# Performance work log

Hardware: AMD Instinct MI355X
Metric: run time of the kernel (lower is better)

The kernel has to match this reference:

```python
"""Two-layer hybrid streaming encoder trunk: one inference step for two request groups sharing the same weights.

Layer i even: half-step SwiGLU -> [multi-scale causal pooling mixer (A) | differential attention with T5 bias (B)]
  as parallel head groups of one combined input projection and one output projection -> half-step SwiGLU
  -> sigmoid-gated per-layer input embedding.
Layer i odd: half-step SwiGLU -> HGRN2 gated linear recurrence with state expansion (C) -> half-step SwiGLU
  -> sigmoid-gated per-layer input embedding.
Every sub-layer is DeepNorm post-normalised: x <- LayerNorm(ALPHA * x + f(x)).
Token mixing is chunk-causal (CHUNK frames); pooling and the recurrence are per-frame causal.

Inputs
  x_prompt     (BATCH, SEQ, D_MODEL)             first SEQ frames of new streams, positions 0..SEQ-1
  x_sample     (DEC_BATCH, DEC_SEQ, D_MODEL)     next frames, positions PAST_LEN..PAST_LEN+DEC_SEQ-1
  cache_diff_k (N_EVEN, DEC_BATCH, PAST_LEN, DA_HEADS, 2*DA_HALF)   keys, [k1 | k2] per head
  cache_diff_v (N_EVEN, DEC_BATCH, PAST_LEN, DA_HEADS, DA_VDIM)
  state_pool   (N_EVEN, DEC_BATCH, POOL_HIST, POOL_WIDTH)  last 15 pooling-input rows
  state_hgrn   (N_ODD, DEC_BATCH, HG_HEADS, HG_DK, HG_DV)  recurrent matrix state
  p_prompt     (DEPTH, BATCH, SEQ, PLE_DIM), p_sample (DEPTH, DEC_BATCH, DEC_SEQ, PLE_DIM)
  weights as built in setup_inputs()
Output tuple
  y_prompt        (BATCH, SEQ, D_MODEL)
  y_sample        (DEC_BATCH, DEC_SEQ, D_MODEL)
  new_k_prompt    (N_EVEN, BATCH, SEQ, DA_HEADS, 2*DA_HALF)
  new_v_prompt    (N_EVEN, BATCH, SEQ, DA_HEADS, DA_VDIM)
  new_k_sample    (N_EVEN, DEC_BATCH, DEC_SEQ, DA_HEADS, 2*DA_HALF)
  new_v_sample    (N_EVEN, DEC_BATCH, DEC_SEQ, DA_HEADS, DA_VDIM)
  new_pool_prompt (N_EVEN, BATCH, POOL_HIST, POOL_WIDTH)
  new_pool_sample (N_EVEN, DEC_BATCH, POOL_HIST, POOL_WIDTH)
  new_hgrn_prompt (N_ODD, BATCH, HG_HEADS, HG_DK, HG_DV)
  new_hgrn_sample (N_ODD, DEC_BATCH, HG_HEADS, HG_DK, HG_DV)
"""
import math
import jax, jax.numpy as jnp
from jax import lax

D_MODEL = 2048
BATCH = 16
SEQ = 2048
DEPTH = 2
DEC_BATCH = 32
DEC_SEQ = 64
PAST_LEN = 2048

CHUNK = 64
PLE_DIM = 256
D_FF = 5632
N_EVEN = (DEPTH + 1) // 2
N_ODD = DEPTH // 2
POOL_WINDOWS = (2, 4, 8, 16)
POOL_WIDTH = D_MODEL // 4
POOL_GROUP_DIM = POOL_WIDTH // len(POOL_WINDOWS)
POOL_HIST = max(POOL_WINDOWS) - 1
DA_VDIM = 128
DA_HALF = DA_VDIM // 2
DA_WIDTH = D_MODEL - POOL_WIDTH
DA_HEADS = DA_WIDTH // DA_VDIM
N_BUCKETS = 32
MAX_DISTANCE = 128
IN_EVEN = POOL_WIDTH + 3 * DA_WIDTH
HG_DK = 128
HG_DV = 128
HG_WIDTH = D_MODEL
HG_HEADS = HG_WIDTH // HG_DK
IN_ODD = 4 * HG_WIDTH
REC_BLOCK = 16
ALPHA = (2 * DEPTH) ** 0.25
BETA = (8 * DEPTH) ** -0.25
EPS = 1e-5
NEG = -1e30


def layer_norm(x, g, b):
    xf = x.astype(jnp.float32)
    mu = jnp.mean(xf, axis=-1, keepdims=True)
    var = jnp.mean(jnp.square(xf - mu), axis=-1, keepdims=True)
    y = (xf - mu) * lax.rsqrt(var + EPS) * g.astype(jnp.float32) + b.astype(jnp.float32)
    return y.astype(x.dtype)


def rms_norm(x, g):
    xf = x.astype(jnp.float32)
    return xf * lax.rsqrt(jnp.mean(jnp.square(xf), axis=-1, keepdims=True) + EPS) * g.astype(jnp.float32)


def swiglu(x, wg, wu, wd):
    return (jax.nn.silu(x @ wg) * (x @ wu)) @ wd


def t5_bucket(rel):
    nb = N_BUCKETS // 2
    max_exact = nb // 2
    n = jnp.abs(rel)
    nf = jnp.maximum(n, 1).astype(jnp.float32)
    large = max_exact + (jnp.log(nf / max_exact) / math.log(MAX_DISTANCE / max_exact)
                         * (nb - max_exact)).astype(jnp.int32)
    large = jnp.minimum(large, nb - 1)
    return jnp.where(rel > 0, nb, 0) + jnp.where(n < max_exact, n, large)


def pool_mixer(u, hist, start_pos, w_grp, scale):
    B, L, _ = u.shape
    full = jnp.concatenate([hist, u], axis=1).astype(jnp.float32)
    cs = jnp.cumsum(full, axis=1)
    cs = jnp.concatenate([jnp.zeros_like(cs[:, :1]), cs], axis=1)
    pos = start_pos + jnp.arange(L)
    outs = []
    for g, w in enumerate(POOL_WINDOWS):
        sl = slice(g * POOL_GROUP_DIM, (g + 1) * POOL_GROUP_DIM)
        s = cs[:, POOL_HIST + 1:POOL_HIST + 1 + L, sl] - cs[:, POOL_HIST + 1 - w:POOL_HIST + 1 - w + L, sl]
        cnt = jnp.minimum(pos + 1, w).astype(jnp.float32)[None, :, None]
        outs.append(s / cnt - full[:, POOL_HIST:, sl])
    pooled = jnp.stack(outs, axis=2)
    y = jnp.einsum('blgc,gcd->blgd', pooled, w_grp.astype(jnp.float32)).reshape(B, L, POOL_WIDTH)
    y = y * scale.astype(jnp.float32)
    return y.astype(u.dtype), full[:, -POOL_HIST:].astype(u.dtype)


def diff_attention(q1, q2, k1, k2, v, q_pos, k_pos, rel_bias, lam):
    B, Lq, H, _ = q1.shape
    bq = 128 if Lq % 128 == 0 else Lq
    nb = Lq // bq
    scale = DA_HALF ** -0.5
    k_chunk = k_pos // CHUNK

    def blocks(t):
        return t.reshape(B, nb, bq, *t.shape[2:]).swapaxes(0, 1)

    def one(args):
        qb1, qb2, qp = args
        rel = k_pos[None, :] - qp[:, None]
        bias = rel_bias[t5_bucket(rel)].transpose(2, 0, 1).astype(jnp.float32)
        mask = k_chunk[None, :] <= (qp // CHUNK)[:, None]

        def probs(qb, k):
            s = jnp.einsum('bqhd,bkhd->bhqk', qb, k).astype(jnp.float32) * scale + bias
            return jax.nn.softmax(jnp.where(mask, s, NEG), axis=-1)

        a = probs(qb1, k1) - lam * probs(qb2, k2)
        return jnp.einsum('bhqk,bkhe->bqhe', a.astype(v.dtype), v)

    o = lax.map(one, (blocks(q1), blocks(q2), q_pos.reshape(nb, bq)))
    return o.swapaxes(0, 1).reshape(B, Lq, H, v.shape[-1])


def even_mixer(x, k_cache, v_cache, pool_hist, layer_idx, w_in, w_out, pool_w, pool_scale,
               lam_q1, lam_k1, lam_q2, lam_k2, norm_g, rel_bias):
    B, L, _ = x.shape
    h = x @ w_in
    u = h[..., :POOL_WIDTH]
    q = h[..., POOL_WIDTH:POOL_WIDTH + DA_WIDTH].reshape(B, L, DA_HEADS, 2 * DA_HALF)
    k = h[..., POOL_WIDTH + DA_WIDTH:POOL_WIDTH + 2 * DA_WIDTH].reshape(B, L, DA_HEADS, 2 * DA_HALF)
    v = h[..., POOL_WIDTH + 2 * DA_WIDTH:].reshape(B, L, DA_HEADS, DA_VDIM)
    past = k_cache.shape[1]
    pool_out, new_hist = pool_mixer(u, pool_hist, past, pool_w, pool_scale)
    k_all = jnp.concatenate([k_cache, k], axis=1)
    v_all = jnp.concatenate([v_cache, v], axis=1)
    q_pos = past + jnp.arange(L, dtype=jnp.int32)
    k_pos = jnp.arange(past + L, dtype=jnp.int32)
    lam_init = 0.8 - 0.6 * math.exp(-0.3 * layer_idx)
    f32 = jnp.float32
    lam = (jnp.exp(jnp.sum(lam_q1.astype(f32) * lam_k1.astype(f32)))
           - jnp.exp(jnp.sum(lam_q2.astype(f32) * lam_k2.astype(f32))) + lam_init)
    o = diff_attention(q[..., :DA_HALF], q[..., DA_HALF:], k_all[..., :DA_HALF], k_all[..., DA_HALF:],
                       v_all, q_pos, k_pos, rel_bias, lam)
    o = (rms_norm(o, norm_g) * (1.0 - lam_init)).reshape(B, L, DA_WIDTH).astype(x.dtype)
    mix = jnp.concatenate([pool_out, o], axis=-1) @ w_out
    return mix, k, v, new_hist


def hgrn_scan(q, k, v, log_f, s0):
    B, L, H, DK = q.shape
    DV = v.shape[-1]
    blk = max(d for d in range(1, REC_BLOCK + 1) if L % d == 0)
    n = L // blk
    causal = jnp.tril(jnp.ones((blk, blk), bool))[None, :, :, None, None]

    def blocks(t):
        return t.reshape(B, n, blk, H, t.shape[-1]).swapaxes(0, 1)

    def step(S, inp):
        qc, kc, vc, gc = inp
        b = jnp.cumsum(gc, axis=1)
        o_inter = jnp.einsum('bthd,bhde->bthe', qc * jnp.exp(b), S)
        dec = jnp.exp(jnp.where(causal, b[:, :, None] - b[:, None, :], -jnp.inf))
        A = jnp.einsum('btshd,bshd->bhts', qc[:, :, None] * dec, kc)
        o_intra = jnp.einsum('bhts,bshe->bthe', A, vc)
        b_last = b[:, -1]
        S = (jnp.exp(b_last)[..., None] * S
             + jnp.einsum('bshd,bshe->bhde', kc * jnp.exp(b_last[:, None] - b), vc))
        return S, o_inter + o_intra

    S, o = lax.scan(step, s0, (blocks(q), blocks(k), blocks(v), blocks(log_f)))
    return o.swapaxes(0, 1).reshape(B, L, H, DV), S


def odd_mixer(x, s0, w_in, w_out, norm_g, lb):
    B, L, _ = x.shape
    f32 = jnp.float32
    h = (x @ w_in).reshape(B, L, 4, HG_HEADS, HG_DK)
    q = jax.nn.silu(h[:, :, 0].astype(f32))
    z = h[:, :, 1].astype(f32)
    inp = h[:, :, 2].astype(f32)
    gate = jax.nn.silu(h[:, :, 3].astype(f32))
    lb = lb.reshape(HG_HEADS, HG_DK)
    log_1mlb = jnp.log1p(-lb)
    log_f = jnp.logaddexp(jnp.log(lb), log_1mlb + jax.nn.log_sigmoid(z))
    k = jnp.exp(log_1mlb + jax.nn.log_sigmoid(-z))
    o, S = hgrn_scan(q, k, inp, log_f, s0.astype(f32))
    o = (rms_norm(o, norm_g) * gate).reshape(B, L, HG_WIDTH).astype(x.dtype)
    return o @ w_out, S.astype(x.dtype)


def trunk(x, p, k_cache, v_cache, pool_hist, hg_state, ln_g, ln_b, w_ffn_gate, w_ffn_up, w_ffn_down,
          w_ple_gate, w_ple_up, w_in_even, w_out_even, pool_w, pool_scale, lam_q1, lam_k1, lam_q2, lam_k2,
          diff_norm_g, rel_bias, w_in_odd, w_out_odd, hgrn_norm_g, lb_all):
    new_k, new_v, new_pool, new_s = [], [], [], []
    for i in range(DEPTH):
        x = layer_norm(ALPHA * x + 0.5 * swiglu(x, w_ffn_gate[i, 0], w_ffn_up[i, 0], w_ffn_down[i, 0]),
                       ln_g[i, 0], ln_b[i, 0])
        if i % 2 == 0:
            e = i // 2
            mix, k, v, ph = even_mixer(x, k_cache[e], v_cache[e], pool_hist[e], i, w_in_even[e], w_out_even[e],
                                       pool_w[e], pool_scale[e], lam_q1[e], lam_k1[e], lam_q2[e], lam_k2[e],
                                       diff_norm_g[e], rel_bias)
            new_k.append(k)
            new_v.append(v)
            new_pool.append(ph)
        else:
            o = i // 2
            mix, s = odd_mixer(x, hg_state[o], w_in_odd[o], w_out_odd[o], hgrn_norm_g[o], lb_all[i])
            new_s.append(s)
        x = layer_norm(ALPHA * x + mix, ln_g[i, 1], ln_b[i, 1])
        x = layer_norm(ALPHA * x + 0.5 * swiglu(x, w_ffn_gate[i, 1], w_ffn_up[i, 1], w_ffn_down[i, 1]),
                       ln_g[i, 2], ln_b[i, 2])
        x = x + jax.nn.sigmoid(x @ w_ple_gate[i]) * (p[i] @ w_ple_up[i])
    return x, jnp.stack(new_k), jnp.stack(new_v), jnp.stack(new_pool), jnp.stack(new_s)


def setup_inputs(seed: int = 0) -> dict:
    key = jax.random.key(seed)
    ks = iter(jax.random.split(key, 40))

    def nrm(shape, scale):
        return jax.random.normal(next(ks), shape, jnp.float32) * scale

    D = D_MODEL
    return {
        'x_prompt': nrm((BATCH, SEQ, D), 1.0),
        'x_sample': nrm((DEC_BATCH, DEC_SEQ, D), 1.0),
        'cache_diff_k': nrm((N_EVEN, DEC_BATCH, PAST_LEN, DA_HEADS, 2 * DA_HALF), 1.0),
        'cache_diff_v': nrm((N_EVEN, DEC_BATCH, PAST_LEN, DA_HEADS, DA_VDIM), 1.0),
        'state_pool': nrm((N_EVEN, DEC_BATCH, POOL_HIST, POOL_WIDTH), 1.0),
        'state_hgrn': nrm((N_ODD, DEC_BATCH, HG_HEADS, HG_DK, HG_DV), 0.5),
        'p_prompt': nrm((DEPTH, BATCH, SEQ, PLE_DIM), 1.0),
        'p_sample': nrm((DEPTH, DEC_BATCH, DEC_SEQ, PLE_DIM), 1.0),
        'ln_g': 1.0 + nrm((DEPTH, 3, D), 0.05),
        'ln_b': nrm((DEPTH, 3, D), 0.02),
        'w_ffn_gate': nrm((DEPTH, 2, D, D_FF), D ** -0.5),
        'w_ffn_up': nrm((DEPTH, 2, D, D_FF), D ** -0.5),
        'w_ffn_down': nrm((DEPTH, 2, D_FF, D), D_FF ** -0.5 * BETA),
        'w_ple_gate': nrm((DEPTH, D, D), D ** -0.5),
        'w_ple_up': nrm((DEPTH, PLE_DIM, D), PLE_DIM ** -0.5),
        'w_in_even': nrm((N_EVEN, D, IN_EVEN), D ** -0.5),
        'w_out_even': nrm((N_EVEN, POOL_WIDTH + DA_WIDTH, D), (POOL_WIDTH + DA_WIDTH) ** -0.5 * BETA),
        'pool_w': nrm((N_EVEN, len(POOL_WINDOWS), POOL_GROUP_DIM, POOL_GROUP_DIM), POOL_GROUP_DIM ** -0.5),
        'pool_scale': 1.0 + nrm((N_EVEN, POOL_WIDTH), 0.1),
        'lam_q1': nrm((N_EVEN, DA_HALF), 0.1),
        'lam_k1': nrm((N_EVEN, DA_HALF), 0.1),
        'lam_q2': nrm((N_EVEN, DA_HALF), 0.1),
        'lam_k2': nrm((N_EVEN, DA_HALF), 0.1),
        'diff_norm_g': 1.0 + nrm((N_EVEN, DA_VDIM), 0.05),
        'rel_bias': nrm((N_BUCKETS, DA_HEADS), 0.5),
        'w_in_odd': nrm((N_ODD, D, IN_ODD), D ** -0.5),
        'w_out_odd': nrm((N_ODD, HG_WIDTH, D), HG_WIDTH ** -0.5 * BETA),
        'hgrn_norm_g': 1.0 + nrm((N_ODD, HG_DV), 0.05),
        'hgrn_lb_logits': nrm((DEPTH, HG_WIDTH), 0.5),
    }


def reference(x_prompt, x_sample, cache_diff_k, cache_diff_v, state_pool, state_hgrn, p_prompt, p_sample,
              ln_g, ln_b, w_ffn_gate, w_ffn_up, w_ffn_down, w_ple_gate, w_ple_up, w_in_even, w_out_even,
              pool_w, pool_scale, lam_q1, lam_k1, lam_q2, lam_k2, diff_norm_g, rel_bias, w_in_odd, w_out_odd,
              hgrn_norm_g, hgrn_lb_logits):
    lbp = jax.nn.softmax(hgrn_lb_logits.astype(jnp.float32), axis=0)
    lb_all = jnp.cumsum(lbp, axis=0) - lbp[0]
    weights = (ln_g, ln_b, w_ffn_gate, w_ffn_up, w_ffn_down, w_ple_gate, w_ple_up, w_in_even, w_out_even,
               pool_w, pool_scale, lam_q1, lam_k1, lam_q2, lam_k2, diff_norm_g, rel_bias, w_in_odd, w_out_odd,
               hgrn_norm_g, lb_all)
    B = x_prompt.shape[0]
    dt = x_prompt.dtype
    empty_k = jnp.zeros((N_EVEN, B, 0, DA_HEADS, 2 * DA_HALF), dt)
    empty_v = jnp.zeros((N_EVEN, B, 0, DA_HEADS, DA_VDIM), dt)
    zero_pool = jnp.zeros((N_EVEN, B, POOL_HIST, POOL_WIDTH), dt)
    zero_s = jnp.zeros((N_ODD, B, HG_HEADS, HG_DK, HG_DV), dt)
    y_prompt, k_p, v_p, pool_p, s_p = trunk(x_prompt, p_prompt, empty_k, empty_v, zero_pool, zero_s, *weights)
    y_sample, k_s, v_s, pool_s, s_s = trunk(x_sample, p_sample, cache_diff_k, cache_diff_v, state_pool,
                                            state_hgrn, *weights)
    return (y_prompt, y_sample, k_p, v_p, k_s, v_s, pool_p, pool_s, s_p, s_s)
```

## Files before the change

kernel.hip:

```cpp
#include <hip/hip_runtime.h>
#include <cstdio>
#include <cstdint>

#ifndef MK_ONE_LAUNCH
#define MK_ONE_LAUNCH 1
#endif

#define LAS __attribute__((address_space(3)))
#define GAS __attribute__((address_space(1)))
typedef unsigned short bf16_t;
typedef short bf16x8 __attribute__((ext_vector_type(8)));
typedef short s16x4 __attribute__((ext_vector_type(4)));
typedef float f32x2 __attribute__((ext_vector_type(2)));
typedef float f32x4 __attribute__((ext_vector_type(4)));
typedef float f32x16 __attribute__((ext_vector_type(16)));
typedef unsigned u32x2 __attribute__((ext_vector_type(2)));
typedef unsigned u32x4 __attribute__((ext_vector_type(4)));

constexpr int D = 2048, FF = 5632, MP = 32768, MS = 2048, M = MP + MS, SEQ = 2048, DSEQ = 64, NB_P = 16, NB_S = 32, PAST = 2048;
constexpr int PLE = 256, POOLW = 512, DAW = 1536, NH = 12, HD = 128, IN_EVEN = 5120, IN_ODD = 8192, HGH = 16;
constexpr float ALPHA = 1.4142135623730951f, LN_EPS = 1e-5f, LOG2E = 1.4426950408889634f;
constexpr float QSCALE = 0.125f * LOG2E;
constexpr float LAM_INIT = 0.2f;

constexpr size_t MiB = 1u << 20;
constexpr size_t WS_CTL = 0, CTL_ZERO_BYTES = 1 * MiB;
constexpr size_t WS_TAB = 1 * MiB;
constexpr size_t TAB_BIAS = 0;
constexpr size_t TAB_LB = 16384;
constexpr size_t TAB_PWT = 65536;
constexpr size_t WS_WGU = 2 * MiB;
constexpr size_t WS_WD = WS_WGU + 176 * MiB;
constexpr size_t WS_WINE = WS_WD + 88 * MiB;
constexpr size_t WS_WOUTE = WS_WINE + 20 * MiB;
constexpr size_t WS_WINO = WS_WOUTE + 8 * MiB;
constexpr size_t WS_WOUTO = WS_WINO + 32 * MiB;
constexpr size_t WS_WPG = WS_WOUTO + 8 * MiB;
constexpr size_t WS_WPU = WS_WPG + 16 * MiB;
constexpr size_t WS_X = WS_WPU + 2 * MiB;
constexpr size_t WS_XB = WS_X + 272 * MiB;
constexpr size_t WS_PB = WS_XB + 136 * MiB;
constexpr size_t WS_R = WS_PB + 34 * MiB;
constexpr size_t WS_H = WS_R;
constexpr size_t WS_PU = WS_R;
constexpr size_t WS_U = WS_R;
constexpr size_t WS_QB = WS_U + 68 * MiB;
constexpr size_t WS_KB = WS_QB + 102 * MiB;
constexpr size_t WS_VB = WS_KB + 96 * MiB;
constexpr size_t WS_MIX = WS_R + 816 * MiB;
constexpr size_t WS_Q2 = WS_R;
constexpr size_t WS_KK = WS_Q2 + 136 * MiB;
constexpr size_t WS_VV = WS_KK + 136 * MiB;
constexpr size_t WS_GG = WS_VV + 136 * MiB;
constexpr size_t WS_FD = WS_GG + 136 * MiB;
static_assert(WS_FD + 272 * MiB == WS_MIX && WS_VB + 96 * MiB <= WS_MIX && WS_H + 374 * MiB <= WS_MIX, "overlay map");
constexpr size_t WS_END = WS_MIX + 136 * MiB;

constexpr int CW_BAR = 4096;
constexpr int CW_QATT = 64;

constexpr int LDS_BYTES = 147456;
constexpr int LDS_ATAB = 131072;
constexpr int LDS_MISC = 139264;

__device__ __forceinline__ unsigned cvt_pk_bf16(float lo, float hi) { unsigned r; asm volatile("v_cvt_pk_bf16_f32 %0, %1, %2" : "=v"(r) : "v"(lo), "v"(hi)); return r; }
__device__ __forceinline__ float bf2f(unsigned short b) { return __builtin_bit_cast(float, (unsigned)b << 16); }
__device__ __forceinline__ float bflo(unsigned w) { return __builtin_bit_cast(float, w << 16); }
__device__ __forceinline__ float bfhi(unsigned w) { return __builtin_bit_cast(float, w & 0xffff0000u); }
__device__ __forceinline__ float fast_exp2(float x) { return __builtin_amdgcn_exp2f(x); }
__device__ __forceinline__ float fast_rcp(float x) { return __builtin_amdgcn_rcpf(x); }
__device__ __forceinline__ float sigmoidf_(float x) { return fast_rcp(1.f + fast_exp2(-x * LOG2E)); }
__device__ __forceinline__ float wave_sum(float v) {
#pragma unroll
    for (int o = 1; o < 64; o <<= 1) v += __shfl_xor(v, o);
    return v;
}
#define LDS_WAIT() asm volatile("s_waitcnt lgkmcnt(0)" ::: "memory")
#define VM_WAIT() asm volatile("s_waitcnt vmcnt(0)" ::: "memory")

namespace pg8 {
constexpr int BM = 256, BK = 64, HALF = 128, HTB = HALF * BK * 2, STAGE_BYTES = 8 * HTB, NXCD = 8, WGM = 8;
__host__ __device__ __forceinline__ int lds_byte(int r, int c) { const int st = (r >> 4) * 2 + (c >> 5), rr = r & 15, cc = c & 31, ob = rr * 64 + cc * 2; return st * 1024 + (ob ^ (((ob >> 9) & 1) << 5)); }
__host__ __device__ __forceinline__ void stage_rc(int b, int& R, int& C) { const int st = b / 1024, sb = b % 1024, swz = sb ^ (((sb >> 9) & 1) << 5); R = (st >> 1) * 16 + swz / 64; C = (st & 1) * 32 + (swz % 64) / 2; }
__host__ __device__ __forceinline__ int perm32(int rho) { const int n = rho >> 4, i = rho & 15; return 8 * (i >> 2) + 4 * n + (i & 3); }
struct Unit { int pm, pn; };
struct Gemm { const bf16_t* A; const bf16_t* Bt; int M, N, K; };
struct StaticOrder {
    int nM, nN, nwg, G, c;
    __host__ __device__ void init(int M_, int N_, int G_, int c_) { nM = M_ / BM; nN = N_ / BM; nwg = nM * nN; G = G_; c = c_; }
    __host__ __device__ bool next(int i, Unit& u) const {
        const long L = (long)i * G + c; if (L >= nwg) return false;
        int wgid = (int)L; { const int q = nwg / NXCD, r = nwg % NXCD, xcd = wgid % NXCD, off = wgid / NXCD; wgid = (xcd < r ? xcd * (q + 1) : r * (q + 1) + (xcd - r) * q) + off; }
        const int nig = WGM * nN, gid = wgid / nig, fm = gid * WGM, gsz = (nM - fm) < WGM ? (nM - fm) : WGM;
        u.pm = fm + ((wgid % nig) % gsz); u.pn = (wgid % nig) / gsz; return true;
    }
    __device__ __forceinline__ void a_ready(const Unit&) const {}
    __device__ __forceinline__ void done(const Unit&) const {}
};

template <class Epi, class Sched, bool ALIGN_EPI = false, bool SP2 = false>
__device__ __forceinline__ void gemm_phase(LAS unsigned char* lds, const Gemm g, const Sched& S, const Epi& E) {
    int tid = threadIdx.x; asm volatile("" : "+v"(tid));
    const int wid = __builtin_amdgcn_readfirstlane(tid >> 6), lane = tid & 63, wr = wid >> 2, wc = wid & 3, fr = lane & 15, fq = lane >> 4;
    int K = g.K; asm volatile("" : "+s"(K));
    const int nt = K / BK;
    unsigned voffA[2], voffB[2];
#pragma unroll
    for (int i = 0; i < 2; ++i) { int R, C; stage_rc(tid * 16 + i * 8192, R, C); const int Rb = Epi::PERM ? ((R & ~31) + perm32(R & 31)) : R;
        voffA[i] = (unsigned)(R * K + C) * 2u; voffB[i] = (unsigned)(Rb * K + C) * 2u; }
    const size_t kstep = (size_t)(BK * 2);
    const size_t hstep = (size_t)HALF * K * 2;
    const size_t tstep = 2 * hstep;
    const unsigned ldsw = (unsigned)wid * 1024u;
    const int aoff = lds_byte(wr * 64 + fr, fq * 8), boff = lds_byte(wc * 32 + fr, fq * 8);
#define PG8_SA(b, h) (((b) * 2 + (h)) * HTB)
#define PG8_SB(b, h) ((4 + (b) * 2 + (h)) * HTB)
#define PG8_STAGE(bufoff, gbase, voff) do { _Pragma("unroll") for (int _i = 0; _i < 2; ++_i) \
        __builtin_amdgcn_global_load_lds((const unsigned*)((const char*)(gbase) + (voff)[_i]), (LAS unsigned*)(lds + (bufoff) + ldsw + _i * 8192), 16, 0, 0); } while (0)
#define PG8_LDA(dst, b, h) do { _Pragma("unroll") for (int m = 0; m < 4; ++m) _Pragma("unroll") for (int k = 0; k < 2; ++k) dst[m][k] = *(const LAS bf16x8*)(lds + PG8_SA(b, h) + aoff + m * 2048 + k * 1024); } while (0)
#define PG8_LDB(dst, b, h) do { _Pragma("unroll") for (int n = 0; n < 2; ++n) _Pragma("unroll") for (int k = 0; k < 2; ++k) dst[n][k] = *(const LAS bf16x8*)(lds + PG8_SB(b, h) + boff + n * 2048 + k * 1024); } while (0)
#define PG8_MMA(ai, bj, At, Bt) do { __builtin_amdgcn_s_setprio(1); _Pragma("unroll") for (int m = 0; m < 4; ++m) _Pragma("unroll") for (int n = 0; n < 2; ++n) _Pragma("unroll") for (int k = 0; k < 2; ++k) \
        acc[ai][bj][m][n] = __builtin_amdgcn_mfma_f32_16x16x32_bf16(Bt[n][k], At[m][k], acc[ai][bj][m][n], 0, 0, 0); __builtin_amdgcn_s_setprio(0); } while (0)
#define PG8_WAIT_V(n) asm volatile("s_waitcnt vmcnt(" #n ")" ::: "memory")
#define PG8_WAIT_L(n) asm volatile("s_waitcnt lgkmcnt(" #n ")" ::: "memory")
#define PG8_BAR __builtin_amdgcn_s_barrier()
#define PG8_SCHED __builtin_amdgcn_sched_barrier(0)
    Unit cur, nxt; int ui = 0;
    if (!S.next(0, cur)) return;
    f32x4 acc[2][2][4][2];
#pragma unroll
    for (int a = 0; a < 2; ++a)
#pragma unroll
        for (int b = 0; b < 2; ++b)
#pragma unroll
            for (int m = 0; m < 4; ++m)
#pragma unroll
                for (int n = 0; n < 2; ++n) acc[a][b][m][n] = (f32x4){0.f, 0.f, 0.f, 0.f};
    bf16x8 At[4][2], B0[2][2], B1[2][2];
    const char* cA = (const char*)g.A + (size_t)cur.pm * tstep; const char* cB = (const char*)g.Bt + (size_t)cur.pn * tstep;
    S.a_ready(cur);
    if constexpr (SP2) {
        PG8_STAGE(PG8_SB(0, 0), cB, voffB); PG8_STAGE(PG8_SB(0, 1), cB + hstep, voffB); PG8_STAGE(PG8_SA(0, 0), cA, voffA); PG8_STAGE(PG8_SA(0, 1), cA + hstep, voffA);
        if (wr == 1) PG8_BAR;
        PG8_WAIT_V(2); PG8_BAR;
        PG8_STAGE(PG8_SB(1, 0), cB + kstep, voffB); PG8_STAGE(PG8_SA(1, 0), cA + kstep, voffA); PG8_STAGE(PG8_SB(1, 1), cB + hstep + kstep, voffB);
        PG8_WAIT_V(6); PG8_BAR;
    } else {
        PG8_STAGE(PG8_SB(0, 0), cB, voffB); PG8_STAGE(PG8_SA(0, 0), cA, voffA); PG8_STAGE(PG8_SB(0, 1), cB + hstep, voffB); PG8_STAGE(PG8_SA(0, 1), cA + hstep, voffA);
        if (wr == 1) PG8_BAR;
        PG8_WAIT_V(4); PG8_BAR;
        PG8_STAGE(PG8_SB(1, 0), cB + kstep, voffB); PG8_STAGE(PG8_SA(1, 0), cA + kstep, voffA); PG8_STAGE(PG8_SB(1, 1), cB + hstep + kstep, voffB);
        PG8_WAIT_V(6); PG8_BAR;
    }
    for (;;) {
        const bool has_next = S.next(ui + 1, nxt);
        const char* nA = has_next ? (const char*)g.A + (size_t)nxt.pm * tstep : cA; const char* nB = has_next ? (const char*)g.Bt + (size_t)nxt.pn * tstep : cB;
        for (int t = 0; t < nt; t += 2) {
            const bool last = (t == nt - 2);
            const char* a1 = cA + (size_t)(t + 1) * kstep;
            const char* a2 = last ? nA : cA + (size_t)(t + 2) * kstep; const char* b2 = last ? nB : cB + (size_t)(t + 2) * kstep;
            const char* a3 = a2 + kstep; const char* b3 = b2 + kstep;
            if (last && has_next) S.a_ready(nxt);
            if constexpr (SP2) {
            PG8_LDB(B0, 0, 0); PG8_LDB(B1, 0, 1); PG8_SCHED; PG8_LDA(At, 0, 0); PG8_STAGE(PG8_SA(1, 1), a1 + hstep, voffA);
            PG8_WAIT_V(8); PG8_WAIT_L(0); PG8_BAR; PG8_MMA(0, 0, At, B0); PG8_MMA(0, 1, At, B1); PG8_BAR; PG8_SCHED;
            PG8_LDA(At, 0, 1); PG8_STAGE(PG8_SB(0, 0), b2, voffB); PG8_STAGE(PG8_SB(0, 1), b2 + hstep, voffB); PG8_STAGE(PG8_SA(0, 0), a2, voffA);
            PG8_WAIT_V(8); PG8_WAIT_L(0); PG8_BAR; PG8_MMA(1, 0, At, B0); PG8_MMA(1, 1, At, B1); PG8_BAR; PG8_SCHED;
            PG8_LDB(B0, 1, 0); PG8_LDB(B1, 1, 1); PG8_SCHED; PG8_LDA(At, 1, 0); PG8_STAGE(PG8_SA(0, 1), a2 + hstep, voffA);
            PG8_WAIT_V(8); PG8_WAIT_L(0); PG8_BAR; PG8_MMA(0, 0, At, B0); PG8_MMA(0, 1, At, B1); PG8_BAR; PG8_SCHED;
            PG8_LDA(At, 1, 1); PG8_STAGE(PG8_SB(1, 0), b3, voffB); PG8_STAGE(PG8_SB(1, 1), b3 + hstep, voffB); PG8_STAGE(PG8_SA(1, 0), a3, voffA);
            PG8_WAIT_V(8); PG8_WAIT_L(0); PG8_BAR; PG8_MMA(1, 0, At, B0); PG8_MMA(1, 1, At, B1); PG8_BAR; PG8_SCHED;
            } else {
            PG8_LDB(B0, 0, 0); PG8_SCHED; PG8_LDA(At, 0, 0); PG8_STAGE(PG8_SA(1, 1), a1 + hstep, voffA);
            PG8_WAIT_L(8); PG8_BAR; PG8_WAIT_L(0); PG8_MMA(0, 0, At, B0); PG8_BAR; PG8_SCHED;
            PG8_LDB(B1, 0, 1); PG8_STAGE(PG8_SB(0, 0), b2, voffB);
            PG8_BAR; PG8_WAIT_L(0); PG8_MMA(0, 1, At, B1); PG8_BAR;
            PG8_LDA(At, 0, 1); PG8_STAGE(PG8_SA(0, 0), a2, voffA);
            PG8_BAR; PG8_WAIT_L(0); PG8_MMA(1, 0, At, B0); PG8_BAR; PG8_SCHED;
            PG8_STAGE(PG8_SB(0, 1), b2 + hstep, voffB);
            PG8_WAIT_V(6); PG8_BAR; PG8_MMA(1, 1, At, B1); PG8_BAR;
            PG8_LDB(B0, 1, 0); PG8_SCHED; PG8_LDA(At, 1, 0); PG8_STAGE(PG8_SA(0, 1), a2 + hstep, voffA);
            PG8_WAIT_L(8); PG8_BAR; PG8_WAIT_L(0); PG8_MMA(0, 0, At, B0); PG8_BAR; PG8_SCHED;
            PG8_LDB(B1, 1, 1); PG8_STAGE(PG8_SB(1, 0), b3, voffB);
            PG8_BAR; PG8_WAIT_L(0); PG8_MMA(0, 1, At, B1); PG8_BAR;
            PG8_LDA(At, 1, 1); PG8_STAGE(PG8_SA(1, 0), a3, voffA);
            PG8_BAR; PG8_WAIT_L(0); PG8_MMA(1, 0, At, B0); PG8_BAR; PG8_SCHED;
            PG8_STAGE(PG8_SB(1, 1), b3 + hstep, voffB);
            PG8_WAIT_V(6); PG8_BAR; PG8_MMA(1, 1, At, B1); PG8_BAR;
            }
        }
        if constexpr (ALIGN_EPI) { if (wr == 0) PG8_BAR; }
        E(acc, cur, wr, wc, fr, fq); S.done(cur);
        if (!has_next) break;
#pragma unroll
        for (int a = 0; a < 2; ++a)
#pragma unroll
            for (int b = 0; b < 2; ++b)
#pragma unroll
                for (int m = 0; m < 4; ++m)
#pragma unroll
                    for (int n = 0; n < 2; ++n) acc[a][b][m][n] = (f32x4){0.f, 0.f, 0.f, 0.f};
        cur = nxt; cA = nA; cB = nB; ++ui;
        if constexpr (ALIGN_EPI) { if (wr == 1) PG8_BAR; }
    }
    PG8_WAIT_V(0);
    if constexpr (!ALIGN_EPI) { if (wr == 0) PG8_BAR; }
    PG8_BAR;
#undef PG8_SA
#undef PG8_SB
#undef PG8_STAGE
#undef PG8_LDA
#undef PG8_LDB
#undef PG8_MMA
#undef PG8_WAIT_V
#undef PG8_WAIT_L
#undef PG8_BAR
#undef PG8_SCHED
}

typedef const f32x4 (&AccRef)[2][2][4][2];
__device__ __forceinline__ u32x4 pack8(f32x4 a, f32x4 b) { u32x4 w; w.x = cvt_pk_bf16(a[0], a[1]); w.y = cvt_pk_bf16(a[2], a[3]); w.z = cvt_pk_bf16(b[0], b[1]); w.w = cvt_pk_bf16(b[2], b[3]); return w; }
__device__ __forceinline__ f32x4 silu4(f32x4 g) { f32x4 r;
#pragma unroll
    for (int i = 0; i < 4; ++i) r[i] = g[i] * fast_rcp(1.f + fast_exp2(-g[i] * LOG2E));
    return r; }

struct EpiFfnUp { static constexpr bool PERM = true;
    bf16_t* H;
    __device__ __forceinline__ void operator()(AccRef acc, const Unit& u, int wr, int wc, int fr, int fq) const {
        const int row0 = u.pm * BM + wr * 64 + fr, col0 = u.pn * HALF + wc * 32 + 8 * fq;
#pragma unroll
        for (int ai = 0; ai < 2; ++ai)
#pragma unroll
            for (int m = 0; m < 4; ++m) { bf16_t* p = H + (size_t)(row0 + ai * HALF + m * 16) * FF + col0;
                const f32x4 h0 = silu4(acc[ai][0][m][0]) * acc[ai][1][m][0], h1 = silu4(acc[ai][0][m][1]) * acc[ai][1][m][1];
                *(u32x4*)p = pack8(h0, h1); }
    }
};
struct EpiResid { static constexpr bool PERM = true;
    const float* xs0; const float* xs1; float* Z; float alpha, beta;
    __device__ __forceinline__ void operator()(AccRef acc, const Unit& u, int wr, int wc, int fr, int fq) const {
        const int row0 = u.pm * BM + wr * 64 + fr, col0 = u.pn * BM + wc * 32 + 8 * fq;
        const float* xs = (u.pm < MP / BM) ? xs0 : xs1 - (size_t)MP * D;
#pragma unroll
        for (int ai = 0; ai < 2; ++ai)
#pragma unroll
            for (int m = 0; m < 4; ++m) { const size_t off = (size_t)(row0 + ai * HALF + m * 16) * D + col0;
#pragma unroll
                for (int bj = 0; bj < 2; ++bj) { const f32x4 x0 = *(const f32x4*)(xs + off + bj * HALF), x1 = *(const f32x4*)(xs + off + bj * HALF + 4);
                    *(f32x4*)(Z + off + bj * HALF) = x0 * alpha + acc[ai][bj][m][0] * beta; *(f32x4*)(Z + off + bj * HALF + 4) = x1 * alpha + acc[ai][bj][m][1] * beta; } }
    }
};
struct EpiInEven { static constexpr bool PERM = true;
    float* U; bf16_t* QB; bf16_t* KB; bf16_t* VB; float* nk0; float* nk1; float* nv0; float* nv1;
    __device__ __forceinline__ void operator()(AccRef acc, const Unit& u, int wr, int wc, int fr, int fq) const {
        const int row0 = u.pm * BM + wr * 64 + fr, cin = wc * 32 + 8 * fq; const bool prompt = u.pm < MP / BM;
        if (u.pn < 2) {
            const int col0 = u.pn * BM + cin;
#pragma unroll
            for (int ai = 0; ai < 2; ++ai)
#pragma unroll
                for (int m = 0; m < 4; ++m) { float* p = U + (size_t)(row0 + ai * HALF + m * 16) * POOLW + col0;
#pragma unroll
                    for (int bj = 0; bj < 2; ++bj) { *(f32x4*)(p + bj * HALF) = acc[ai][bj][m][0]; *(f32x4*)(p + bj * HALF + 4) = acc[ai][bj][m][1]; } }
        } else if (u.pn < 8) {
            const int col0 = (u.pn - 2) * BM + cin;
#pragma unroll
            for (int ai = 0; ai < 2; ++ai)
#pragma unroll
                for (int m = 0; m < 4; ++m) { bf16_t* p = QB + (size_t)(row0 + ai * HALF + m * 16) * DAW + col0;
#pragma unroll
                    for (int bj = 0; bj < 2; ++bj) *(u32x4*)(p + bj * HALF) = pack8(acc[ai][bj][m][0] * QSCALE, acc[ai][bj][m][1] * QSCALE); }
        } else {
            const bool isk = u.pn < 14; const int col0 = (u.pn - (isk ? 8 : 14)) * BM + cin;
            float* o32 = isk ? (prompt ? nk0 : nk1 - (size_t)MP * DAW) : (prompt ? nv0 : nv1 - (size_t)MP * DAW);
            bf16_t* o16 = isk ? KB : VB;
#pragma unroll
            for (int ai = 0; ai < 2; ++ai)
#pragma unroll
                for (int m = 0; m < 4; ++m) { const size_t off = (size_t)(row0 + ai * HALF + m * 16) * DAW + col0;
#pragma unroll
                    for (int bj = 0; bj < 2; ++bj) { *(f32x4*)(o32 + off + bj * HALF) = acc[ai][bj][m][0]; *(f32x4*)(o32 + off + bj * HALF + 4) = acc[ai][bj][m][1];
                        if (prompt) *(u32x4*)(o16 + off + bj * HALF) = pack8(acc[ai][bj][m][0], acc[ai][bj][m][1]); } }
        }
    }
};
struct EpiInOdd { static constexpr bool PERM = true;
    bf16_t* Q2; bf16_t* KK; bf16_t* VV; bf16_t* GG; float* FD; const float* lbv;
    __device__ __forceinline__ void operator()(AccRef acc, const Unit& u, int wr, int wc, int fr, int fq) const {
        const int row0 = u.pm * BM + wr * 64 + fr, seg = u.pn >> 3, col0 = (u.pn & 7) * BM + wc * 32 + 8 * fq;
        if (seg == 1) {
#pragma unroll
            for (int bj = 0; bj < 2; ++bj) { const f32x4 lb0 = *(const f32x4*)(lbv + col0 + bj * HALF), lb1 = *(const f32x4*)(lbv + col0 + bj * HALF + 4);
#pragma unroll
                for (int ai = 0; ai < 2; ++ai)
#pragma unroll
                    for (int m = 0; m < 4; ++m) { const size_t off = (size_t)(row0 + ai * HALF + m * 16) * D + col0 + bj * HALF;
                        f32x4 f0, f1, k0, k1;
#pragma unroll
                        for (int i = 0; i < 4; ++i) { const float z0 = acc[ai][bj][m][0][i], z1 = acc[ai][bj][m][1][i];
                            const float e0 = fast_exp2(-z0 * LOG2E), e1 = fast_exp2(-z1 * LOG2E);
                            const float s0 = fast_rcp(1.f + e0), s1 = fast_rcp(1.f + e1);
                            f0[i] = lb0[i] + (1.f - lb0[i]) * s0; f1[i] = lb1[i] + (1.f - lb1[i]) * s1;
                            k0[i] = (1.f - lb0[i]) * (1.f - s0); k1[i] = (1.f - lb1[i]) * (1.f - s1); }
                        *(f32x4*)(FD + off) = f0; *(f32x4*)(FD + off + 4) = f1; *(u32x4*)(KK + off) = pack8(k0, k1); } }
        } else {
            bf16_t* O = Q2 + (size_t)seg * ((size_t)M * D); const bool act = seg != 2;
#pragma unroll
            for (int ai = 0; ai < 2; ++ai)
#pragma unroll
                for (int m = 0; m < 4; ++m) { bf16_t* p = O + (size_t)(row0 + ai * HALF + m * 16) * D + col0;
#pragma unroll
                    for (int bj = 0; bj < 2; ++bj) { f32x4 a0 = acc[ai][bj][m][0], a1 = acc[ai][bj][m][1]; if (act) { a0 = silu4(a0); a1 = silu4(a1); }
                        *(u32x4*)(p + bj * HALF) = pack8(a0, a1); } }
        }
    }
};
struct EpiBf16 { static constexpr bool PERM = true;
    bf16_t* O; int ldc;
    __device__ __forceinline__ void operator()(AccRef acc, const Unit& u, int wr, int wc, int fr, int fq) const {
        const int row0 = u.pm * BM + wr * 64 + fr, col0 = u.pn * BM + wc * 32 + 8 * fq;
#pragma unroll
        for (int ai = 0; ai < 2; ++ai)
#pragma unroll
            for (int m = 0; m < 4; ++m) { bf16_t* p = O + (size_t)(row0 + ai * HALF + m * 16) * ldc + col0;
#pragma unroll
                for (int bj = 0; bj < 2; ++bj) *(u32x4*)(p + bj * HALF) = pack8(acc[ai][bj][m][0], acc[ai][bj][m][1]); }
    }
};
struct EpiPle { static constexpr bool PERM = true;
    float* X; bf16_t* XB; const bf16_t* PU; float* y0; float* y1; int last;
    __device__ __forceinline__ void operator()(AccRef acc, const Unit& u, int wr, int wc, int fr, int fq) const {
        const int row0 = u.pm * BM + wr * 64 + fr, col0 = u.pn * BM + wc * 32 + 8 * fq;
        float* yo = (u.pm < MP / BM) ? y0 : y1 - (size_t)MP * D;
#pragma unroll
        for (int ai = 0; ai < 2; ++ai)
#pragma unroll
            for (int m = 0; m < 4; ++m) { const size_t off = (size_t)(row0 + ai * HALF + m * 16) * D + col0;
#pragma unroll
                for (int bj = 0; bj < 2; ++bj) { const size_t o = off + bj * HALF;
                    const f32x4 x0 = *(const f32x4*)(X + o), x1 = *(const f32x4*)(X + o + 4); const u32x4 pw = *(const u32x4*)(PU + o);
                    const f32x4 p0 = {bflo(pw.x), bfhi(pw.x), bflo(pw.y), bfhi(pw.y)}, p1 = {bflo(pw.z), bfhi(pw.z), bflo(pw.w), bfhi(pw.w)};
                    f32x4 r0, r1;
#pragma unroll
                    for (int i = 0; i < 4; ++i) { r0[i] = x0[i] + sigmoidf_(acc[ai][bj][m][0][i]) * p0[i]; r1[i] = x1[i] + sigmoidf_(acc[ai][bj][m][1][i]) * p1[i]; }
                    if (last) { *(f32x4*)(yo + o) = r0; *(f32x4*)(yo + o + 4) = r1; }
                    else { *(f32x4*)(X + o) = r0; *(f32x4*)(X + o + 4) = r1; *(u32x4*)(XB + o) = pack8(r0, r1); } } }
    }
};
}

#define XB_TMO      128
#define XB_XCNT(j)  (256  + 64 * (j))
#define XB_XSUB(j)  (1280 + 64 * (j))
#define XB_XGEN(j)  (2304 + 64 * (j))
#define XB_TOP      3328
#define XB_TOPGEN   3392
#define XCD_BAR_WORDS 3456
#define XB_SPIN_CAP (1u << 18)
__device__ __forceinline__ unsigned xb_ld(unsigned* p)              { return __hip_atomic_load(p, __ATOMIC_RELAXED, __HIP_MEMORY_SCOPE_AGENT); }
__device__ __forceinline__ unsigned xb_add(unsigned* p, unsigned v) { return __hip_atomic_fetch_add(p, v, __ATOMIC_RELAXED, __HIP_MEMORY_SCOPE_AGENT); }
__device__ __forceinline__ unsigned xb_xcc_id() { return (unsigned)__builtin_amdgcn_s_getreg((3 << 11) | 20) & 0xFu; }
#define XB_SPIN(cond, bar) do { unsigned _sp = 0; while (cond) { __builtin_amdgcn_s_sleep(1); \
    if ((++_sp & 255u) == 0u) { if (xb_ld(&(bar)[XB_TMO])) break; if (_sp > XB_SPIN_CAP) { atomicAdd(&(bar)[XB_TMO], 1u); break; } } } } while (0)
struct XcdBarrier { unsigned* bar; unsigned x; volatile LAS unsigned* st; };
__device__ __forceinline__ XcdBarrier xcd_barrier_post(unsigned* bar, volatile LAS unsigned* st) {
    XcdBarrier b; b.bar = bar; b.x = xb_xcc_id(); b.st = st;
    if (threadIdx.x == 0) (void)xb_add(&bar[XB_XCNT(b.x)], 1u);
    return b;
}
__device__ __forceinline__ void xcd_barrier_complete(unsigned* bar, unsigned x, unsigned& nloc, unsigned& nx) {
    const unsigned G = gridDim.x * gridDim.y * gridDim.z;
    unsigned sum, cnt, mine, sp = 0u;
    for (;;) {
        sum = 0u; cnt = 0u; mine = 0u;
#pragma unroll
        for (unsigned j = 0; j < 16; ++j) { const unsigned c = xb_ld(&bar[XB_XCNT(j)]); sum += c; cnt += (c > 0u) ? 1u : 0u; mine = (j == x) ? c : mine; }
        if (sum == G) break;
        __builtin_amdgcn_s_sleep(1);
        if ((++sp & 255u) == 0u) { if (xb_ld(&bar[XB_TMO])) break; if (sp > XB_SPIN_CAP) { atomicAdd(&bar[XB_TMO], 1u); break; } }
    }
    nloc = mine > 0u ? mine : 1u; nx = cnt > 0u ? cnt : 1u;
}
__device__ __forceinline__ void xcd_barrier(const XcdBarrier& b) {
    asm volatile("s_waitcnt vmcnt(0)" ::: "memory");
    __syncthreads();
    if (threadIdx.x == 0) {
        unsigned* bar = b.bar;
        __builtin_amdgcn_s_waitcnt(0);
        unsigned nloc = b.st[0], nx = b.st[1];
        if (nloc == 0u) { xcd_barrier_complete(bar, b.x, nloc, nx); b.st[0] = nloc; b.st[1] = nx; }
        const unsigned old = xb_add(&bar[XB_XSUB(b.x)], 1u);
        const unsigned gen = old / nloc;
        if (old + 1u == (gen + 1u) * nloc) {
            __builtin_amdgcn_fence(__ATOMIC_RELEASE, "agent");
            asm volatile("s_waitcnt vmcnt(0)" ::: "memory");
            const unsigned og = xb_add(&bar[XB_TOP], 1u);
            const unsigned tg = og / nx;
            if (og + 1u == (tg + 1u) * nx) xb_add(&bar[XB_TOPGEN], 1u);
            else XB_SPIN(xb_ld(&bar[XB_TOPGEN]) == tg, bar);
            __builtin_amdgcn_fence(__ATOMIC_ACQUIRE, "agent");
            xb_add(&bar[XB_XGEN(b.x)], 1u);
            asm volatile("s_waitcnt vmcnt(0)" ::: "memory");
        } else {
            XB_SPIN(xb_ld(&bar[XB_XGEN(b.x)]) == gen, bar);
            __builtin_amdgcn_fence(__ATOMIC_ACQUIRE, "agent");
            asm volatile("s_waitcnt vmcnt(0)" ::: "memory");
        }
    }
    __syncthreads();
}

struct Args { const float* in[29]; float* out; unsigned char* ws; int ph_lo, ph_hi; };
enum { I_XP = 0, I_XS, I_CK, I_CV, I_SPOOL, I_SHG, I_PP, I_PS, I_LNG, I_LNB, I_WG, I_WU, I_WD, I_WPG, I_WPU, I_WINE, I_WOUTE, I_POOLW, I_POOLS,
       I_LQ1, I_LK1, I_LQ2, I_LK2, I_DNG, I_RELB, I_WINO, I_WOUTO, I_HNG, I_LBL };
constexpr size_t O_YP = 0, O_YS = O_YP + (size_t)MP * D, O_KP = O_YS + (size_t)MS * D, O_VP = O_KP + (size_t)MP * DAW, O_KS = O_VP + (size_t)MP * DAW, O_VS = O_KS + (size_t)MS * DAW,
                 O_PLP = O_VS + (size_t)MS * DAW, O_PLS = O_PLP + (size_t)NB_P * 15 * POOLW, O_HGP = O_PLS + (size_t)NB_S * 15 * POOLW, O_HGS = O_HGP + (size_t)NB_P * HGH * 128 * 128,
                 O_END = O_HGS + (size_t)NB_S * HGH * 128 * 128;

__device__ __forceinline__ void tr_item(const float* W, int K, int N, bf16_t* WT, int k0, int n0, int drow0, LAS float* scr, int lane) {
#pragma unroll 8
    for (int i = 0; i < 32; ++i) { const int kk = 2 * i + (lane >> 5); scr[kk * 33 + (lane & 31)] = W[(size_t)(k0 + kk) * N + n0 + (lane & 31)]; }
    LDS_WAIT(); asm volatile("" ::: "memory");
    const int c = lane & 7;
#pragma unroll
    for (int j = 0; j < 4; ++j) { const int n = (lane >> 3) + 8 * j; const LAS float* s = scr + (8 * c) * 33 + n;
        u32x4 o; o.x = cvt_pk_bf16(s[0 * 33], s[1 * 33]); o.y = cvt_pk_bf16(s[2 * 33], s[3 * 33]); o.z = cvt_pk_bf16(s[4 * 33], s[5 * 33]); o.w = cvt_pk_bf16(s[6 * 33], s[7 * 33]);
        *(u32x4*)(WT + (size_t)(drow0 + n) * K + k0 + 8 * c) = o; }
    LDS_WAIT(); asm volatile("" ::: "memory");
}
__device__ __forceinline__ void tr_matrix_item(const float* W, int K, int N, bf16_t* WT, int kind, int item, LAS float* scr, int lane) {
    const int nblk = N / 32, kb = item / nblk, nb = item % nblk, n0 = 32 * nb;
    const int drow0 = kind == 0 ? n0 : (256 * (n0 >> 7) + (n0 & 127) + (kind == 2 ? 128 : 0));
    tr_item(W, K, N, WT, 64 * kb, n0, drow0, scr, lane);
}
__device__ __forceinline__ int t5_bucket(int rel) {
    const int n = rel < 0 ? -rel : rel; int b;
    if (n < 8) b = n; else { b = 8 + (n >= 12) + (n >= 16) + (n >= 23) + (n >= 32) + (n >= 46) + (n >= 64) + (n >= 91); }
    return b + (rel > 0 ? 16 : 0);
}
__device__ __forceinline__ void p0_prologue(const Args& a, LAS unsigned char* lds, int vcu, int NGW) {
    int tid = threadIdx.x; asm volatile("" : "+v"(tid)); const int lane = tid & 63, wave = __builtin_amdgcn_readfirstlane(tid >> 6);
    const int gw = vcu * 8 + wave;
    unsigned char* ws = a.ws;
    LAS float* scr = (LAS float*)(lds + wave * 16384);
    constexpr int I_GU = (D / 64) * (FF / 32), I_DN = (FF / 64) * (D / 32), I_INE = (D / 64) * (IN_EVEN / 32), I_SQ = (D / 64) * (D / 32), I_INO = (D / 64) * (IN_ODD / 32), I_PU = (PLE / 64) * (D / 32);
    constexpr int NITEMS = 4 * (2 * I_GU + I_DN) + I_INE + I_SQ + I_INO + I_SQ + 2 * I_SQ + 2 * I_PU;
    constexpr int I_FFN = 2 * I_GU + I_DN;
    for (int it = gw; it < NITEMS; it += NGW) {
        int r = it;
        if (r < 4 * I_FFN) { const int s = r / I_FFN; r -= s * I_FFN;
            bf16_t* wgu = (bf16_t*)(ws + WS_WGU) + (size_t)s * 2 * FF * D; bf16_t* wd = (bf16_t*)(ws + WS_WD) + (size_t)s * D * FF;
            if (r < I_GU) tr_matrix_item(a.in[I_WG] + (size_t)s * D * FF, D, FF, wgu, 1, r, scr, lane);
            else if (r < 2 * I_GU) tr_matrix_item(a.in[I_WU] + (size_t)s * D * FF, D, FF, wgu, 2, r - I_GU, scr, lane);
            else tr_matrix_item(a.in[I_WD] + (size_t)s * FF * D, FF, D, wd, 0, r - 2 * I_GU, scr, lane);
            continue; }
        r -= 4 * I_FFN;
        if (r < I_INE) { tr_matrix_item(a.in[I_WINE], D, IN_EVEN, (bf16_t*)(ws + WS_WINE), 0, r, scr, lane); continue; } r -= I_INE;
        if (r < I_SQ) { tr_matrix_item(a.in[I_WOUTE], D, D, (bf16_t*)(ws + WS_WOUTE), 0, r, scr, lane); continue; } r -= I_SQ;
        if (r < I_INO) { tr_matrix_item(a.in[I_WINO], D, IN_ODD, (bf16_t*)(ws + WS_WINO), 0, r, scr, lane); continue; } r -= I_INO;
        if (r < I_SQ) { tr_matrix_item(a.in[I_WOUTO], D, D, (bf16_t*)(ws + WS_WOUTO), 0, r, scr, lane); continue; } r -= I_SQ;
        if (r < I_SQ) { tr_matrix_item(a.in[I_WPG], D, D, (bf16_t*)(ws + WS_WPG), 0, r, scr, lane); continue; } r -= I_SQ;
        if (r < I_SQ) { tr_matrix_item(a.in[I_WPG] + (size_t)D * D, D, D, (bf16_t*)(ws + WS_WPG) + (size_t)D * D, 0, r, scr, lane); continue; } r -= I_SQ;
        if (r < I_PU) { tr_matrix_item(a.in[I_WPU], PLE, D, (bf16_t*)(ws + WS_WPU), 0, r, scr, lane); continue; } r -= I_PU;
        tr_matrix_item(a.in[I_WPU] + (size_t)PLE * D, PLE, D, (bf16_t*)(ws + WS_WPU) + (size_t)D * PLE, 0, r, scr, lane);
    }
    { const size_t gt = (size_t)gw * 64 + lane, GT = (size_t)NGW * 64; bf16_t* XB = (bf16_t*)(ws + WS_XB);
      for (size_t i = gt; i < (size_t)M * D / 8; i += GT) { const size_t e = i * 8; const float* src = e < (size_t)MP * D ? a.in[I_XP] + e : a.in[I_XS] + (e - (size_t)MP * D);
          const f32x4 v0 = *(const f32x4*)src, v1 = *(const f32x4*)(src + 4); *(u32x4*)(XB + e) = pg8::pack8(v0, v1); }
      bf16_t* PB = (bf16_t*)(ws + WS_PB);
      for (size_t i = gt; i < (size_t)2 * M * PLE / 8; i += GT) { const size_t e = i * 8; const int l = (int)(e / ((size_t)M * PLE)); const size_t r = e - (size_t)l * M * PLE;
          const float* src = r < (size_t)MP * PLE ? a.in[I_PP] + (size_t)l * MP * PLE + r : a.in[I_PS] + (size_t)l * MS * PLE + (r - (size_t)MP * PLE);
          const f32x4 v0 = *(const f32x4*)src, v1 = *(const f32x4*)(src + 4); *(u32x4*)(PB + e) = pg8::pack8(v0, v1); }
      float* tb = (float*)(ws + WS_TAB + TAB_BIAS);
      for (size_t i = gt; i < (size_t)NH * 256; i += GT) { const int h = (int)(i >> 8), idx = (int)(i & 255); const int rel = idx - 191;
          const float* rb = a.in[I_RELB]; tb[i] = idx < 255 ? (rb[t5_bucket(rel) * NH + h] - rb[15 * NH + h]) * LOG2E : 0.f; }
      float* lbv = (float*)(ws + WS_TAB + TAB_LB);
      for (size_t i = gt; i < (size_t)D; i += GT) { const float l0 = a.in[I_LBL][i], l1 = a.in[I_LBL][D + i]; const float mx = fmaxf(l0, l1), e0 = __expf(l0 - mx), e1 = __expf(l1 - mx); lbv[i] = e1 / (e0 + e1); }
      bf16_t* pwt = (bf16_t*)(ws + WS_TAB + TAB_PWT);
      for (size_t i = gt; i < (size_t)4 * 128 * 128; i += GT) { const int g = (int)(i >> 14), n = (int)((i >> 7) & 127), k = (int)(i & 127);
          pwt[i] = (bf16_t)(cvt_pk_bf16(a.in[I_POOLW][((size_t)g * 128 + k) * 128 + n], 0.f) & 0xffffu); }
    }
}

__device__ __forceinline__ void ln_phase(float* X, bf16_t* XB, const float* g, const float* b, int vcu, int NGW) {
    int tid = threadIdx.x; asm volatile("" : "+v"(tid)); const int lane = tid & 63, wave = __builtin_amdgcn_readfirstlane(tid >> 6);
    const int gw = vcu * 8 + wave;
    f32x4 gv[8], bv[8];
#pragma unroll
    for (int j = 0; j < 8; ++j) { gv[j] = *(const f32x4*)(g + (j * 64 + lane) * 4); bv[j] = *(const f32x4*)(b + (j * 64 + lane) * 4); }
    for (int row = gw; row < M; row += NGW) {
        float* xr = X + (size_t)row * D; f32x4 v[8]; float s = 0.f;
#pragma unroll
        for (int j = 0; j < 8; ++j) { v[j] = *(const f32x4*)(xr + (j * 64 + lane) * 4); s += (v[j][0] + v[j][1]) + (v[j][2] + v[j][3]); }
        const float mean = wave_sum(s) * (1.f / D); float s2 = 0.f;
#pragma unroll
        for (int j = 0; j < 8; ++j) { v[j] = v[j] - mean; s2 += (v[j][0] * v[j][0] + v[j][1] * v[j][1]) + (v[j][2] * v[j][2] + v[j][3] * v[j][3]); }
        const float rstd = 1.f / sqrtf(wave_sum(s2) * (1.f / D) + LN_EPS);
        bf16_t* xb = XB + (size_t)row * D;
#pragma unroll
        for (int j = 0; j < 8; ++j) { const f32x4 o = v[j] * rstd * gv[j] + bv[j]; *(f32x4*)(xr + (j * 64 + lane) * 4) = o;
            u32x2 w; w.x = cvt_pk_bf16(o[0], o[1]); w.y = cvt_pk_bf16(o[2], o[3]); *(u32x2*)(xb + (j * 64 + lane) * 4) = w; }
    }
}

#define KSWZ(row, colB) ((row) * 256 + ((colB) ^ (((row) & 7) << 4)))
__device__ __forceinline__ int crow(int r, int hi) { return (r & 3) + 8 * (r >> 2) + 4 * hi; }
__device__ __forceinline__ void pool_phase(const Args& a, LAS unsigned char* lds) {
    int tid = threadIdx.x; asm volatile("" : "+v"(tid)); const int lane = tid & 63, wave = __builtin_amdgcn_readfirstlane(tid >> 6);
    const float* U = (const float*)(a.ws + WS_U); bf16_t* MIX = (bf16_t*)(a.ws + WS_MIX); const bf16_t* pwt = (const bf16_t*)(a.ws + WS_TAB + TAB_PWT);
    LAS float* full = (LAS float*)lds;
    LAS unsigned char* pa = lds + 40960;
    const int r32 = lane & 31, hi = lane >> 5;
    for (int unit = blockIdx.x; unit < (M / 64) * 4; unit += gridDim.x) {
        const int rb = unit >> 2, g = unit & 3, r0 = rb * 64; const bool smp = r0 >= MP;
        const int t0 = smp ? 0 : (r0 & (SEQ - 1)); const int bs = smp ? (r0 - MP) / DSEQ : 0;
        for (int p = tid; p < 79 * 32; p += 512) { const int i = p >> 5, c4 = (p & 31) * 4; const int t = t0 - 15 + i; f32x4 v = {0.f, 0.f, 0.f, 0.f};
            if (t >= 0) v = *(const f32x4*)(U + (size_t)(r0 - 15 + i) * POOLW + g * 128 + c4);
            else if (smp) v = *(const f32x4*)(a.in[I_SPOOL] + ((size_t)bs * 15 + (15 + t)) * POOLW + g * 128 + c4);
            *(LAS f32x4*)(full + i * 128 + c4) = v; }
        __syncthreads();
        { const int c = tid & 127, rq = tid >> 7, w = 2 << g;
          for (int tt = rq * 16; tt < rq * 16 + 16; ++tt) { float s = 0.f;
              for (int j = 0; j < w; ++j) s += full[(15 + tt - j) * 128 + c];
              const int cnt = smp ? w : ((t0 + tt + 1) < w ? (t0 + tt + 1) : w);
              const float pv = s / (float)cnt - full[(15 + tt) * 128 + c];
              *(LAS bf16_t*)(pa + KSWZ(tt, c * 2)) = (bf16_t)(cvt_pk_bf16(pv, 0.f) & 0xffffu); } }
        __syncthreads();
        { const int rt = wave >> 2, ct = wave & 3; f32x16 acc = {};
#pragma unroll
          for (int s = 0; s < 8; ++s) { const bf16x8 af = *(const LAS bf16x8*)(pa + KSWZ(32 * rt + r32, (16 * s + 8 * hi) * 2));
              const bf16x8 bfr = *(const bf16x8*)(pwt + ((size_t)g * 128 + 32 * ct + r32) * 128 + 16 * s + 8 * hi);
              acc = __builtin_amdgcn_mfma_f32_32x32x16_bf16(af, bfr, acc, 0, 0, 0); }
          const int n = g * 128 + 32 * ct + r32; const float sc = a.in[I_POOLS][n];
#pragma unroll
          for (int r = 0; r < 16; ++r) { const int row = r0 + 32 * rt + crow(r, hi); MIX[(size_t)row * D + n] = (bf16_t)(cvt_pk_bf16(acc[r] * sc, 0.f) & 0xffffu); } }
        __syncthreads();
    }
    { float* op = a.out + O_PLP; float* os = a.out + O_PLS;
      for (int i = blockIdx.x * 512 + tid; i < NB_P * 15 * POOLW; i += gridDim.x * 512) { const int c = i & 511, j = (i >> 9) % 15, b = i / (15 * POOLW); op[i] = U[((size_t)b * SEQ + SEQ - 15 + j) * POOLW + c]; }
      for (int i = blockIdx.x * 512 + tid; i < NB_S * 15 * POOLW; i += gridDim.x * 512) { const int c = i & 511, j = (i >> 9) % 15, b = i / (15 * POOLW); os[i] = U[((size_t)MP + (size_t)b * DSEQ + DSEQ - 15 + j) * POOLW + c]; } }
}

namespace att {
__device__ __forceinline__ int v_st(int k, int c) { const int kk = (k & ~0xC) | ((k & 4) << 1) | ((k & 8) >> 1); return ((kk >> 3) * 4 + (c >> 5)) * 512 + ((kk & 7) * 32 + (c & 31)) * 2; }
__device__ __forceinline__ int v_rd_base(int lane) { return ((lane & 3) << 3) | (((lane >> 2) & 3) << 6) | (((lane >> 4) & 1) << 5) | (((lane >> 5) & 1) << 8); }
constexpr int v_rd_off(int d0, int ks, int half) { return d0 * 512 + ks * 4096 + half * 2048; }
template <int OFF> __device__ __forceinline__ s16x4 tr_read(unsigned vb) { s16x4 r; asm volatile("ds_read_b64_tr_b16 %0, %1 offset:%2" : "=&v"(r) : "v"(vb), "i"(OFF) : "memory"); return r; }
template <int D0, int H> __device__ __forceinline__ void pv_half(f32x16& od, unsigned vb, bf16x8 pa0, bf16x8 pa1) {
    const s16x4 l0 = tr_read<v_rd_off(D0, 2 * H, 0)>(vb), h0 = tr_read<v_rd_off(D0, 2 * H, 1)>(vb), l1 = tr_read<v_rd_off(D0, 2 * H + 1, 0)>(vb), h1 = tr_read<v_rd_off(D0, 2 * H + 1, 1)>(vb);
    asm volatile("s_waitcnt lgkmcnt(0)" ::: "memory"); __builtin_amdgcn_sched_barrier(0);
#define PK(L, H_) (bf16x8){L[0], L[1], L[2], L[3], H_[0], H_[1], H_[2], H_[3]}
    od = __builtin_amdgcn_mfma_f32_32x32x16_bf16(pa0, PK(l0, h0), od, 0, 0, 0);
    od = __builtin_amdgcn_mfma_f32_32x32x16_bf16(pa1, PK(l1, h1), od, 0, 0, 0);
#undef PK
}
__device__ __forceinline__ u32x4 ld_bf8(const bf16_t* p) { return *(const u32x4*)p; }
__device__ __forceinline__ u32x4 ld_f8(const float* p) { const f32x4 a = *(const f32x4*)p, b = *(const f32x4*)(p + 4); return pg8::pack8(a, b); }

__device__ __forceinline__ void scores_h(f32x16& a, f32x16& b, const LAS unsigned char* Ks, int krow, const bf16x8* qr, int hi, bool near, const LAS float* tb, int idx) {
    a = (f32x16){}; b = (f32x16){};
#pragma unroll
    for (int d0 = 0; d0 < 4; ++d0) { const bf16x8 k0 = *(const LAS bf16x8*)(Ks + KSWZ(krow, (d0 * 16 + hi * 8) * 2)); a = __builtin_amdgcn_mfma_f32_32x32x16_bf16(k0, qr[d0], a, 0, 0, 0); }
#pragma unroll
    for (int d0 = 4; d0 < 8; ++d0) { const bf16x8 k0 = *(const LAS bf16x8*)(Ks + KSWZ(krow, (d0 * 16 + hi * 8) * 2)); b = __builtin_amdgcn_mfma_f32_32x32x16_bf16(k0, qr[d0], b, 0, 0, 0); }
    if (near) {
#pragma unroll
        for (int r = 0; r < 16; ++r) { const float v0 = tb[idx + (r & 3) + 8 * (r >> 2)]; a[r] += v0; b[r] += v0; }
    }
}
__device__ __forceinline__ float xhalf_max(float v) { auto rr = __builtin_amdgcn_permlane32_swap(__float_as_uint(v), __float_as_uint(v), false, false); return fmaxf(__uint_as_float(rr[0]), __uint_as_float(rr[1])); }
__device__ __forceinline__ float xhalf_sum(float v) { auto rr = __builtin_amdgcn_permlane32_swap(__float_as_uint(v), __float_as_uint(v), false, false); return __uint_as_float(rr[0]) + __uint_as_float(rr[1]); }
__device__ __forceinline__ void stat_update(float& m, float& l, const f32x16& x) {
    float mx = x[0];
#pragma unroll
    for (int r = 1; r < 16; ++r) mx = fmaxf(mx, x[r]);
    mx = xhalf_max(mx); const float mn = fmaxf(m, mx); float s = 0.f;
#pragma unroll
    for (int r = 0; r < 16; ++r) s += fast_exp2(x[r] - mn);
    l = l * fast_exp2(m - mn) + s; m = mn;
}
#define PK4(P, BASE, OUT) do { unsigned a0_ = cvt_pk_bf16(P[BASE + 0], P[BASE + 1]), a1_ = cvt_pk_bf16(P[BASE + 2], P[BASE + 3]);   \
    unsigned b0_ = cvt_pk_bf16(P[BASE + 4], P[BASE + 5]), b1_ = cvt_pk_bf16(P[BASE + 6], P[BASE + 7]);                              \
    auto r0_ = __builtin_amdgcn_permlane32_swap(a0_, b0_, false, false); auto r1_ = __builtin_amdgcn_permlane32_swap(a1_, b1_, false, false); \
    u32x4 w_ = {r0_[0], r1_[0], r0_[1], r1_[1]}; OUT = __builtin_bit_cast(bf16x8, w_); } while (0)

template <bool SAMPLE>
__device__ __forceinline__ void attn_unit(const Args& a, LAS unsigned char* lds, int uidx, int tid_in, int wave, float lam) {
    int tid = tid_in; asm volatile("" : "+v"(tid));
    const int lane = tid & 63, r32 = lane & 31, hi = lane >> 5;
    const bf16_t* QB = (const bf16_t*)(a.ws + WS_QB); const bf16_t* KB = (const bf16_t*)(a.ws + WS_KB); const bf16_t* VB = (const bf16_t*)(a.ws + WS_VB); bf16_t* MIX = (bf16_t*)(a.ws + WS_MIX);
    LAS float* tb = (LAS float*)(lds + LDS_ATAB);
    int b, h, qb = 0, h0 = 0;
    if (SAMPLE) { b = uidx / 3; h0 = (uidx % 3) * 4; h = h0 + (wave >> 1); }
    else { const int k = uidx; qb = 7 - k / (NB_P * NH); const int bh = k % (NB_P * NH); b = bh / NH; h = bh % NH; }
    const int nsteps = SAMPLE ? 33 : qb + 1;
    const int cw = SAMPLE ? 32 : 4 * qb + (wave >> 1);
    const size_t qrow = SAMPLE ? (size_t)MP + (size_t)b * DSEQ + 32 * (wave & 1) : (size_t)b * SEQ + qb * 256 + 32 * wave;
    if (SAMPLE) { for (int i = tid; i < 1024; i += 512) tb[i] = ((const float*)(a.ws + WS_TAB + TAB_BIAS))[(h0 + (i >> 8)) * 256 + (i & 255)]; }
    else { if (tid < 256) tb[tid] = ((const float*)(a.ws + WS_TAB + TAB_BIAS))[h * 256 + tid]; }
    const LAS float* tbw = tb + (SAMPLE ? 256 * (wave >> 1) : 0);
    bf16x8 qr[8];
    { const bf16_t* qp = QB + (qrow + r32) * DAW + h * HD + hi * 8;
#pragma unroll
      for (int d0 = 0; d0 < 8; ++d0) qr[d0] = *(const bf16x8*)(qp + d0 * 16); }
    const int sr = tid >> 4, sc = (tid & 15) * 8;
    const int kst0 = KSWZ(sr, sc * 2), kst1 = KSWZ(32 + sr, sc * 2), vst0 = v_st(sr, sc), vst1 = v_st(32 + sr, sc);
    float m1 = -1e30f, l1 = 0.f, m2 = -1e30f, l2 = 0.f;
    const int jlo = SAMPLE ? (wave >> 1) : 0, jhi = SAMPLE ? (wave >> 1) : 3;
    const int idxw = -64 * cw - 32 * (wave & 1) - r32 + 191 + 4 * hi;
#define ATT_STAGE(WITHV) do { _Pragma("unroll 1") for (int j = 0; j < 4; ++j) { LAS unsigned char* Ks = lds + j * 32768; LAS unsigned char* Vs = Ks + 16384;                    \
        if (SAMPLE) { const int hh = h0 + j; const float* kp; const float* vp; size_t rs;                                                                                  \
            if (s < 32) { const size_t o_ = (((size_t)b * PAST + 64 * s + sr) * NH + hh) * HD + sc; kp = a.in[I_CK] + o_; vp = a.in[I_CV] + o_; rs = (size_t)32 * NH * HD; }        \
            else { const size_t o_ = ((size_t)b * DSEQ + sr) * DAW + hh * HD + sc; kp = a.out + O_KS + o_; vp = a.out + O_VS + o_; rs = (size_t)32 * DAW; }                      \
            { const u32x4 k0 = ld_f8(kp), k1 = ld_f8(kp + rs); *(LAS u32x4*)(Ks + kst0) = k0; *(LAS u32x4*)(Ks + kst1) = k1; }                                             \
            if (WITHV) { const u32x4 v0 = ld_f8(vp), v1 = ld_f8(vp + rs); *(LAS u32x4*)(Vs + vst0) = v0; *(LAS u32x4*)(Vs + vst1) = v1; }                                    \
        } else { const size_t o_ = ((size_t)b * SEQ + 64 * (4 * s + j) + sr) * DAW + h * HD + sc;                                                                        \
            { const u32x4 k0 = ld_bf8(KB + o_), k1 = ld_bf8(KB + o_ + (size_t)32 * DAW); *(LAS u32x4*)(Ks + kst0) = k0; *(LAS u32x4*)(Ks + kst1) = k1; }                   \
            if (WITHV) { const u32x4 v0 = ld_bf8(VB + o_), v1 = ld_bf8(VB + o_ + (size_t)32 * DAW); *(LAS u32x4*)(Vs + vst0) = v0; *(LAS u32x4*)(Vs + vst1) = v1; } } } } while (0)
#pragma unroll 1
    for (int s = 0; s < nsteps; ++s) {
        ATT_STAGE(false);
        __syncthreads();
#pragma unroll 1
        for (int j = jlo; j <= jhi; ++j) { const int t = SAMPLE ? s : 4 * s + j;
            if (t > cw) break;
            const bool near = t >= cw - 2; const LAS unsigned char* Ks = lds + j * 32768; const int idx = near ? idxw + 64 * t : 0;
#pragma unroll
            for (int hf = 0; hf < 2; ++hf) { f32x16 x, y; scores_h(x, y, Ks, 32 * hf + r32, qr, hi, near, tbw, idx + 32 * hf); stat_update(m1, l1, x); stat_update(m2, l2, y); } }
        __syncthreads();
    }
    const float il1 = fast_rcp(xhalf_sum(l1)), cl2 = lam * fast_rcp(xhalf_sum(l2));
    f32x16 o[4] = {};
#pragma unroll 1
    for (int s = 0; s < nsteps; ++s) {
        ATT_STAGE(true);
        __syncthreads();
#pragma unroll 1
        for (int j = jlo; j <= jhi; ++j) { const int t = SAMPLE ? s : 4 * s + j;
            if (t > cw) break;
            const LAS unsigned char* Ks = lds + j * 32768; const bool near = t >= cw - 2; const int idx = near ? idxw + 64 * t : 0;
            const unsigned vb = (unsigned)(size_t)(Ks + 16384) + (unsigned)v_rd_base(lane);
            { f32x16 x, y; scores_h(x, y, Ks, r32, qr, hi, near, tbw, idx);
#pragma unroll
              for (int r = 0; r < 16; ++r) x[r] = fast_exp2(x[r] - m1) * il1 - fast_exp2(y[r] - m2) * cl2;
              bf16x8 pa0, pa1; PK4(x, 0, pa0); PK4(x, 8, pa1);
              pv_half<0, 0>(o[0], vb, pa0, pa1); pv_half<1, 0>(o[1], vb, pa0, pa1); pv_half<2, 0>(o[2], vb, pa0, pa1); pv_half<3, 0>(o[3], vb, pa0, pa1); }
            { f32x16 x, y; scores_h(x, y, Ks, 32 + r32, qr, hi, near, tbw, idx + 32);
#pragma unroll
              for (int r = 0; r < 16; ++r) x[r] = fast_exp2(x[r] - m1) * il1 - fast_exp2(y[r] - m2) * cl2;
              bf16x8 pa0, pa1; PK4(x, 0, pa0); PK4(x, 8, pa1);
              pv_half<0, 1>(o[0], vb, pa0, pa1); pv_half<1, 1>(o[1], vb, pa0, pa1); pv_half<2, 1>(o[2], vb, pa0, pa1); pv_half<3, 1>(o[3], vb, pa0, pa1); } }
        __syncthreads();
    }
#undef ATT_STAGE
    float ss[16];
#pragma unroll
    for (int r = 0; r < 16; ++r) { float v = o[0][r] * o[0][r] + o[1][r] * o[1][r] + o[2][r] * o[2][r] + o[3][r] * o[3][r];
#pragma unroll
        for (int sft = 1; sft < 32; sft <<= 1) v += __shfl_xor(v, sft);
        ss[r] = (1.f - LAM_INIT) / sqrtf(v * (1.f / HD) + LN_EPS); }
    float gq[4];
#pragma unroll
    for (int d0 = 0; d0 < 4; ++d0) gq[d0] = a.in[I_DNG][32 * d0 + r32];
#pragma unroll
    for (int r = 0; r < 16; ++r) { bf16_t* op = MIX + (qrow + crow(r, hi)) * D + POOLW + h * HD + r32;
#pragma unroll
        for (int d0 = 0; d0 < 4; ++d0) op[32 * d0] = (bf16_t)(cvt_pk_bf16(o[d0][r] * ss[r] * gq[d0], 0.f) & 0xffffu); }
}
constexpr int N_SAMPLE_UNITS = NB_S * 3, N_PROMPT_UNITS = NB_P * NH * 8, N_UNITS = N_SAMPLE_UNITS + N_PROMPT_UNITS;
}

__device__ __forceinline__ void attn_phase(const Args& a, LAS unsigned char* lds) {
    int tid = threadIdx.x; asm volatile("" : "+v"(tid)); const int lane = tid & 63, wave = __builtin_amdgcn_readfirstlane(tid >> 6);
    float lam;
    { const float p1 = a.in[I_LQ1][lane] * a.in[I_LK1][lane], p2 = a.in[I_LQ2][lane] * a.in[I_LK2][lane]; lam = __expf(wave_sum(p1)) - __expf(wave_sum(p2)) + LAM_INIT; }
    unsigned* qhead = (unsigned*)(a.ws + WS_CTL) + CW_QATT;
    volatile LAS unsigned* bc = (volatile LAS unsigned*)(lds + LDS_MISC + 64);
    for (;;) {
        if (tid == 0) *bc = atomicAdd(qhead, 1u);
        __syncthreads();
        const int u = (int)*bc;
        __syncthreads();
        if (u >= att::N_UNITS) break;
        if (u < att::N_SAMPLE_UNITS) att::attn_unit<true>(a, lds, u, tid, wave, lam);
        else att::attn_unit<false>(a, lds, u - att::N_SAMPLE_UNITS, tid, wave, lam);
    }
}

__device__ __forceinline__ void hgrn_phase(const Args& a, LAS unsigned char* lds) {
    int tid = threadIdx.x; asm volatile("" : "+v"(tid)); const int lane = tid & 63, wave = __builtin_amdgcn_readfirstlane(tid >> 6);
    const bf16_t* Q2 = (const bf16_t*)(a.ws + WS_Q2); const bf16_t* KK = (const bf16_t*)(a.ws + WS_KK); const bf16_t* VV = (const bf16_t*)(a.ws + WS_VV); const bf16_t* GG = (const bf16_t*)(a.ws + WS_GG);
    const float* FD = (const float*)(a.ws + WS_FD); bf16_t* MIX = (bf16_t*)(a.ws + WS_MIX);
    LAS float* qs = (LAS float*)lds; LAS float* ks = qs + 2048; LAS float* fs = ks + 2048; LAS float* vs = fs + 2048; LAS float* red = vs + 2048;
    const int e = tid & 127, dq = tid >> 7;
    for (int unit = blockIdx.x; unit < NB_P * HGH + NB_S * HGH; unit += gridDim.x) {
        const bool smp = unit >= NB_P * HGH; const int bh = smp ? unit - NB_P * HGH : unit; const int b = bh >> 4, h = bh & 15;
        const int T = smp ? DSEQ : SEQ; const size_t row0 = smp ? (size_t)MP + (size_t)b * DSEQ : (size_t)b * SEQ;
        float S[32];
        if (smp) { const float* sp = a.in[I_SHG] + (((size_t)b * HGH + h) * 128 + 32 * dq) * 128 + e;
#pragma unroll
            for (int d = 0; d < 32; ++d) S[d] = sp[(size_t)d * 128]; }
        else {
#pragma unroll
            for (int d = 0; d < 32; ++d) S[d] = 0.f; }
        for (int t0 = 0; t0 < T; t0 += 16) {
            { const int tt = tid >> 5, c4 = (tid & 31) * 4; const size_t off = (row0 + t0 + tt) * D + h * 128 + c4;
              const u32x2 qw = *(const u32x2*)(Q2 + off), kw = *(const u32x2*)(KK + off), vw = *(const u32x2*)(VV + off); const f32x4 fv = *(const f32x4*)(FD + off);
              *(LAS f32x4*)(qs + tt * 128 + c4) = (f32x4){bflo(qw.x), bfhi(qw.x), bflo(qw.y), bfhi(qw.y)};
              *(LAS f32x4*)(ks + tt * 128 + c4) = (f32x4){bflo(kw.x), bfhi(kw.x), bflo(kw.y), bfhi(kw.y)};
              *(LAS f32x4*)(vs + tt * 128 + c4) = (f32x4){bflo(vw.x), bfhi(vw.x), bflo(vw.y), bfhi(vw.y)};
              *(LAS f32x4*)(fs + tt * 128 + c4) = fv; }
            __syncthreads();
#pragma unroll 2
            for (int tt = 0; tt < 16; ++tt) { const float v = vs[tt * 128 + e]; float acc = 0.f;
#pragma unroll
                for (int dd = 0; dd < 32; dd += 4) { const f32x4 f4 = *(const LAS f32x4*)(fs + tt * 128 + 32 * dq + dd), k4 = *(const LAS f32x4*)(ks + tt * 128 + 32 * dq + dd), q4 = *(const LAS f32x4*)(qs + tt * 128 + 32 * dq + dd);
#pragma unroll
                    for (int i = 0; i < 4; ++i) { S[dd + i] = f4[i] * S[dd + i] + k4[i] * v; acc += q4[i] * S[dd + i]; } }
                red[(tt * 4 + dq) * 128 + e] = acc; }
            __syncthreads();
            { const int tt = tid >> 5, c4 = (tid & 31) * 4; f32x4 ov = *(const LAS f32x4*)(red + (tt * 4 + 0) * 128 + c4);
#pragma unroll
              for (int q = 1; q < 4; ++q) ov += *(const LAS f32x4*)(red + (tt * 4 + q) * 128 + c4);
              float ssq = (ov[0] * ov[0] + ov[1] * ov[1]) + (ov[2] * ov[2] + ov[3] * ov[3]);
#pragma unroll
              for (int sft = 1; sft < 32; sft <<= 1) ssq += __shfl_xor(ssq, sft);
              const float rstd = 1.f / sqrtf(ssq * (1.f / 128) + LN_EPS);
              const size_t off = (row0 + t0 + tt) * D + h * 128 + c4; const u32x2 gw = *(const u32x2*)(GG + off); const f32x4 gn = *(const f32x4*)(a.in[I_HNG] + c4);
              const f32x4 gt = {bflo(gw.x), bfhi(gw.x), bflo(gw.y), bfhi(gw.y)}; const f32x4 r = ov * rstd * gn * gt;
              u32x2 w; w.x = cvt_pk_bf16(r[0], r[1]); w.y = cvt_pk_bf16(r[2], r[3]); *(u32x2*)(MIX + off) = w; }
        }
        { float* sp = a.out + (smp ? O_HGS : O_HGP) + (((size_t)b * HGH + h) * 128 + 32 * dq) * 128 + e;
#pragma unroll
          for (int d = 0; d < 32; ++d) sp[(size_t)d * 128] = S[d]; }
        __syncthreads();
    }
}

constexpr int N_PHASES = 25;
__global__ void __launch_bounds__(512, 2) fwd(Args a) {
    extern __shared__ __attribute__((aligned(16))) unsigned char lds_raw[];
    LAS unsigned char* lds = (LAS unsigned char*)lds_raw;
    const int tid = threadIdx.x;
    const int G = gridDim.x; const int vcu = (G % 8 == 0) ? ((int)blockIdx.x % 8) * (G / 8) + (int)blockIdx.x / 8 : (int)blockIdx.x;
    const int NGW = G * 8;
    unsigned char* ws = a.ws;
    for (int u = tid; u < 64; u += 512) ((LAS unsigned*)(lds + LDS_MISC))[u] = 0u;
    __syncthreads();
#if MK_ONE_LAUNCH
    XcdBarrier bar = xcd_barrier_post((unsigned*)(ws + WS_CTL) + CW_BAR, (volatile LAS unsigned*)(lds + LDS_MISC + 32));
#define GRID_BAR() xcd_barrier(bar)
#else
#define GRID_BAR() do {} while (0)
#endif
    const int lo = a.ph_lo, hi = a.ph_hi;
#ifndef PHASE_MASK
#define PHASE_MASK 0xFFFF
#endif
#define KIND(n) (((PHASE_MASK) >> (n)) & 1)
#define IN(k) (lo <= (k) && (k) < hi)
#define SEAM(k) do { if (IN(k) && IN((k) + 1)) GRID_BAR(); } while (0)
    float* X = (float*)(ws + WS_X); bf16_t* XB = (bf16_t*)(ws + WS_XB); bf16_t* H = (bf16_t*)(ws + WS_H); bf16_t* MIX = (bf16_t*)(ws + WS_MIX); bf16_t* PU = (bf16_t*)(ws + WS_PU);

    if (KIND(0) && IN(0)) { p0_prologue(a, lds, vcu, NGW); } SEAM(0);

#pragma unroll
    for (int l = 0; l < 2; ++l) {
        const int pb = 1 + 12 * l;
        const float* lng = a.in[I_LNG] + (size_t)l * 3 * D; const float* lnb = a.in[I_LNB] + (size_t)l * 3 * D;
#pragma unroll
        for (int j = 0; j < 2; ++j) {
            const int p = pb + 7 * j; const int s = 2 * l + j;
            if (KIND(1) && IN(p)) { pg8::Gemm g{(l == 1 && j == 0) ? MIX : XB  , (const bf16_t*)(ws + WS_WGU) + (size_t)s * 2 * FF * D, M, 2 * FF, D}; pg8::StaticOrder S; S.init(M, 2 * FF, G, (int)blockIdx.x);
                pg8::EpiFfnUp E{H}; pg8::gemm_phase<pg8::EpiFfnUp, pg8::StaticOrder, true, true>(lds, g, S, E); }
            SEAM(p);
            if (KIND(2) && IN(p + 1)) { pg8::Gemm g{H, (const bf16_t*)(ws + WS_WD) + (size_t)s * D * FF, M, D, FF}; pg8::StaticOrder S; S.init(M, D, G, (int)blockIdx.x);
                const bool first = (l == 0 && j == 0);
                pg8::EpiResid E{first ? a.in[I_XP] : X, first ? a.in[I_XS] : X + (size_t)MP * D, X, ALPHA, 0.5f};
                pg8::gemm_phase<pg8::EpiResid, pg8::StaticOrder, true, true>(lds, g, S, E); }
            SEAM(p + 1);
            if (KIND(3) && IN(p + 2)) ln_phase(X, XB, lng + (size_t)(2 * j) * D, lnb + (size_t)(2 * j) * D, vcu, NGW);
            SEAM(p + 2);
            if (j == 0) {
                if (l == 0) {
                    if (KIND(4) && IN(pb + 3)) { pg8::Gemm g{XB, (const bf16_t*)(ws + WS_WINE), M, IN_EVEN, D}; pg8::StaticOrder S; S.init(M, IN_EVEN, G, (int)blockIdx.x);
                        pg8::EpiInEven E{(float*)(ws + WS_U), (bf16_t*)(ws + WS_QB), (bf16_t*)(ws + WS_KB), (bf16_t*)(ws + WS_VB), a.out + O_KP, a.out + O_KS, a.out + O_VP, a.out + O_VS};
                        pg8::gemm_phase<pg8::EpiInEven, pg8::StaticOrder, true, true>(lds, g, S, E); }
                    SEAM(pb + 3);
                    if (IN(pb + 4)) { if (KIND(5)) attn_phase(a, lds); if (KIND(6)) pool_phase(a, lds); }
                    SEAM(pb + 4);
                } else {
                    if (KIND(7) && IN(pb + 3)) { pg8::Gemm g{XB, (const bf16_t*)(ws + WS_WINO), M, IN_ODD, D}; pg8::StaticOrder S; S.init(M, IN_ODD, G, (int)blockIdx.x);
                        pg8::EpiInOdd E{(bf16_t*)(ws + WS_Q2), (bf16_t*)(ws + WS_KK), (bf16_t*)(ws + WS_VV), (bf16_t*)(ws + WS_GG), (float*)(ws + WS_FD), (const float*)(ws + WS_TAB + TAB_LB)};
                        pg8::gemm_phase<pg8::EpiInOdd, pg8::StaticOrder, true, true>(lds, g, S, E); }
                    SEAM(pb + 3);
                    if (KIND(8) && IN(pb + 4)) hgrn_phase(a, lds);
                    SEAM(pb + 4);
                }
                if (KIND(9) && IN(pb + 5)) { pg8::Gemm g{MIX, (const bf16_t*)(ws + (l == 0 ? WS_WOUTE : WS_WOUTO)), M, D, D}; pg8::StaticOrder S; S.init(M, D, G, (int)blockIdx.x);
                    pg8::EpiResid E{X, X + (size_t)MP * D, X, ALPHA, 1.0f};
                    pg8::gemm_phase<pg8::EpiResid, pg8::StaticOrder, true, true>(lds, g, S, E); }
                SEAM(pb + 5);
                if (KIND(3) && IN(pb + 6)) ln_phase(X, XB, lng + (size_t)1 * D, lnb + (size_t)1 * D, vcu, NGW);
                SEAM(pb + 6);
            }
        }
        if (KIND(10) && IN(pb + 10)) { pg8::Gemm g{(const bf16_t*)(ws + WS_PB) + (size_t)l * M * PLE, (const bf16_t*)(ws + WS_WPU) + (size_t)l * D * PLE, M, D, PLE}; pg8::StaticOrder S; S.init(M, D, G, (int)blockIdx.x);
            pg8::EpiBf16 E{PU, D}; pg8::gemm_phase<pg8::EpiBf16, pg8::StaticOrder, true, true>(lds, g, S, E); }
        SEAM(pb + 10);
        if (KIND(11) && IN(pb + 11)) { pg8::Gemm g{XB, (const bf16_t*)(ws + WS_WPG) + (size_t)l * D * D, M, D, D}; pg8::StaticOrder S; S.init(M, D, G, (int)blockIdx.x);
            pg8::EpiPle E{X, MIX, PU, a.out + O_YP, a.out + O_YS, l == 1 ? 1 : 0};
            pg8::gemm_phase<pg8::EpiPle, pg8::StaticOrder, true, true>(lds, g, S, E); }
        SEAM(pb + 11);
    }
#undef IN
#undef SEAM
}

extern "C" void kernel_launch(void* const* d_in, const int* in_sizes, int n_in, void* d_out, int out_size, void* d_ws, size_t ws_size, hipStream_t stream) {
    static int grid = 0;
    if (grid == 0) {
        if (n_in != 29 || (size_t)out_size != O_END || ws_size < WS_END) { fprintf(stderr, "kernel_launch: shape mismatch: n_in %d out %d (want %zu) ws %zu (want >= %zu)\n", n_in, out_size, (size_t)O_END, ws_size, (size_t)WS_END); grid = -1; return; }
        int dev = 0, cus = 0, per_cu = 0;
        if (hipGetDevice(&dev) != hipSuccess || hipDeviceGetAttribute(&cus, hipDeviceAttributeMultiprocessorCount, dev) != hipSuccess) { fprintf(stderr, "kernel_launch: device query failed\n"); grid = -1; return; }
        if (hipFuncSetAttribute((const void*)fwd, hipFuncAttributeMaxDynamicSharedMemorySize, LDS_BYTES) != hipSuccess) { fprintf(stderr, "kernel_launch: hipFuncSetAttribute failed\n"); grid = -1; return; }
        if (hipOccupancyMaxActiveBlocksPerMultiprocessor(&per_cu, (const void*)fwd, 512, LDS_BYTES) != hipSuccess || per_cu < 1) fprintf(stderr, "kernel_launch: occupancy query reports %d blocks per CU\n", per_cu);
        (void)hipGetLastError();
        grid = cus;
    }
    if (grid < 0) return;
    if (hipMemsetAsync((char*)d_ws + WS_CTL, 0, CTL_ZERO_BYTES, stream) != hipSuccess) { fprintf(stderr, "kernel_launch: memset failed\n"); return; }
    Args a{};
    for (int i = 0; i < 29; ++i) a.in[i] = (const float*)d_in[i];
    a.out = (float*)d_out; a.ws = (unsigned char*)d_ws;
#if MK_ONE_LAUNCH
    a.ph_lo = 0; a.ph_hi = N_PHASES;
    hipLaunchKernelGGL(fwd, dim3(grid), dim3(512), LDS_BYTES, stream, a);
#else
    for (int p = 0; p < N_PHASES; ++p) { a.ph_lo = p; a.ph_hi = p + 1; hipLaunchKernelGGL(fwd, dim3(grid), dim3(512), LDS_BYTES, stream, a); }
#endif
    const hipError_t le = hipPeekAtLastError();
    if (le != hipSuccess) fprintf(stderr, "kernel_launch: launch failed: %s\n", hipGetErrorName(le));
}
```

Before: 15.16 ms.

## Rewrite HGRN recurrence as chunked MFMA scan with precomputed decay factors

Result: faster. 14.06 ms (-7.3%).

```diff
diff --git a/kernel.hip b/kernel.hip
--- a/kernel.hip
+++ b/kernel.hip
@@ -6,6 +6,30 @@
 #define MK_ONE_LAUNCH 1
 #endif
 
+#ifndef REP_P0
+#define REP_P0 1
+#endif
+#ifndef REP_UP
+#define REP_UP 1
+#endif
+#ifndef REP_ATT
+#define REP_ATT 1
+#endif
+#ifndef REP_POOL
+#define REP_POOL 1
+#endif
+#ifndef REP_HG
+#define REP_HG 1
+#endif
+#ifndef REP_LN
+#define REP_LN 1
+#endif
+#ifndef REP_DN
+#define REP_DN 1
+#endif
+#ifndef REP_INE
+#define REP_INE 1
+#endif
 #define LAS __attribute__((address_space(3)))
 #define GAS __attribute__((address_space(1)))
 typedef unsigned short bf16_t;
@@ -48,12 +72,14 @@
 constexpr size_t WS_KB = WS_QB + 102 * MiB;
 constexpr size_t WS_VB = WS_KB + 96 * MiB;
 constexpr size_t WS_MIX = WS_R + 816 * MiB;
-constexpr size_t WS_Q2 = WS_R;
-constexpr size_t WS_KK = WS_Q2 + 136 * MiB;
-constexpr size_t WS_VV = WS_KK + 136 * MiB;
+constexpr size_t WS_QE = WS_R;
+constexpr size_t WS_KI = WS_QE + 136 * MiB;
+constexpr size_t WS_VV = WS_KI + 136 * MiB;
 constexpr size_t WS_GG = WS_VV + 136 * MiB;
-constexpr size_t WS_FD = WS_GG + 136 * MiB;
-static_assert(WS_FD + 272 * MiB == WS_MIX && WS_VB + 96 * MiB <= WS_MIX && WS_H + 374 * MiB <= WS_MIX, "overlay map");
+constexpr size_t WS_KD = WS_GG + 136 * MiB;
+constexpr size_t WS_EB = WS_KD + 136 * MiB;
+static_assert(WS_EB + 17 * MiB <= WS_MIX && WS_VB + 96 * MiB <= WS_MIX && WS_H + 374 * MiB <= WS_MIX, "overlay map");
+constexpr size_t WS_Z = WS_R + 374 * MiB;
 constexpr size_t WS_END = WS_MIX + 136 * MiB;
 
 constexpr int CW_BAR = 4096;
@@ -285,35 +311,42 @@
         }
     }
 };
+__device__ __forceinline__ float scan16(float x) {
+#define DPP_SHR(v, n) __builtin_bit_cast(float, __builtin_amdgcn_update_dpp(0, __builtin_bit_cast(int, v), 0x110 + (n), 0xf, 0xf, true))
+    x += DPP_SHR(x, 1); x += DPP_SHR(x, 2); x += DPP_SHR(x, 4); x += DPP_SHR(x, 8);
+#undef DPP_SHR
+    return x; }
 struct EpiInOdd { static constexpr bool PERM = true;
-    bf16_t* Q2; bf16_t* KK; bf16_t* VV; bf16_t* GG; float* FD; const float* lbv;
+    unsigned char* wsb; const float* lbv;
     __device__ __forceinline__ void operator()(AccRef acc, const Unit& u, int wr, int wc, int fr, int fq) const {
-        const int row0 = u.pm * BM + wr * 64 + fr, seg = u.pn >> 3, col0 = (u.pn & 7) * BM + wc * 32 + 8 * fq;
-        if (seg == 1) {
-#pragma unroll
-            for (int bj = 0; bj < 2; ++bj) { const f32x4 lb0 = *(const f32x4*)(lbv + col0 + bj * HALF), lb1 = *(const f32x4*)(lbv + col0 + bj * HALF + 4);
-#pragma unroll
-                for (int ai = 0; ai < 2; ++ai)
-#pragma unroll
-                    for (int m = 0; m < 4; ++m) { const size_t off = (size_t)(row0 + ai * HALF + m * 16) * D + col0 + bj * HALF;
-                        f32x4 f0, f1, k0, k1;
-#pragma unroll
-                        for (int i = 0; i < 4; ++i) { const float z0 = acc[ai][bj][m][0][i], z1 = acc[ai][bj][m][1][i];
-                            const float e0 = fast_exp2(-z0 * LOG2E), e1 = fast_exp2(-z1 * LOG2E);
-                            const float s0 = fast_rcp(1.f + e0), s1 = fast_rcp(1.f + e1);
-                            f0[i] = lb0[i] + (1.f - lb0[i]) * s0; f1[i] = lb1[i] + (1.f - lb1[i]) * s1;
-                            k0[i] = (1.f - lb0[i]) * (1.f - s0); k1[i] = (1.f - lb1[i]) * (1.f - s1); }
-                        *(f32x4*)(FD + off) = f0; *(f32x4*)(FD + off + 4) = f1; *(u32x4*)(KK + off) = pack8(k0, k1); } }
+        const int row0 = u.pm * BM + wr * 64 + fr, cb = (u.pn >> 1) * HALF + wc * 32 + 8 * fq;
+#define AT(T, base, boff) ((T*)(wsb + (size_t)(unsigned)((base) + (boff))))
+        if ((u.pn & 1) == 0) {
+            const f32x4 lb0 = *(const f32x4*)(lbv + cb), lb1 = *(const f32x4*)(lbv + cb + 4);
+            const int l15 = (int)((threadIdx.x & 48u) | 15u);
+#pragma unroll
+            for (int ai = 0; ai < 2; ++ai)
+#pragma unroll
+                for (int m = 0; m < 4; ++m) { const int row = row0 + ai * HALF + m * 16; const unsigned off = ((unsigned)row * D + cb) * 2u;
+                    f32x4 qe[2], ki[2], kd[2]; float* e = AT(float, (unsigned)WS_EB, ((unsigned)(row >> 4) * D + cb) * 4u);
+#pragma unroll
+                    for (int n = 0; n < 2; ++n)
+#pragma unroll
+                        for (int i = 0; i < 4; ++i) { const float q = acc[ai][0][m][n][i], z = acc[ai][1][m][n][i], lb = n ? lb1[i] : lb0[i];
+                            const float sg = fast_rcp(1.f + fast_exp2(-z * LOG2E)); const float f = lb + (1.f - lb) * sg, kk = (1.f - lb) * (1.f - sg);
+                            const float b = scan16(__builtin_amdgcn_logf(f)); const float bl = __shfl(b, l15, 64);
+                            qe[n][i] = q * fast_rcp(1.f + fast_exp2(-q * LOG2E)) * fast_exp2(b); ki[n][i] = kk * fast_exp2(-b); kd[n][i] = kk * fast_exp2(bl - b);
+                            if (fr == 15) e[4 * n + i] = fast_exp2(b); }
+                    *AT(u32x4, (unsigned)WS_QE, off) = pack8(qe[0], qe[1]); *AT(u32x4, (unsigned)WS_KI, off) = pack8(ki[0], ki[1]); *AT(u32x4, (unsigned)WS_KD, off) = pack8(kd[0], kd[1]);
+                    __builtin_amdgcn_sched_barrier(0); }
         } else {
-            bf16_t* O = Q2 + (size_t)seg * ((size_t)M * D); const bool act = seg != 2;
 #pragma unroll
             for (int ai = 0; ai < 2; ++ai)
 #pragma unroll
-                for (int m = 0; m < 4; ++m) { bf16_t* p = O + (size_t)(row0 + ai * HALF + m * 16) * D + col0;
-#pragma unroll
-                    for (int bj = 0; bj < 2; ++bj) { f32x4 a0 = acc[ai][bj][m][0], a1 = acc[ai][bj][m][1]; if (act) { a0 = silu4(a0); a1 = silu4(a1); }
-                        *(u32x4*)(p + bj * HALF) = pack8(a0, a1); } }
+                for (int m = 0; m < 4; ++m) { const unsigned off = ((unsigned)(row0 + ai * HALF + m * 16) * D + cb) * 2u;
+                    *AT(u32x4, (unsigned)WS_VV, off) = pack8(acc[ai][0][m][0], acc[ai][0][m][1]); *AT(u32x4, (unsigned)WS_GG, off) = pack8(silu4(acc[ai][1][m][0]), silu4(acc[ai][1][m][1])); }
         }
+#undef AT
     }
 };
 struct EpiBf16 { static constexpr bool PERM = true;
@@ -431,7 +464,8 @@
 }
 __device__ __forceinline__ void tr_matrix_item(const float* W, int K, int N, bf16_t* WT, int kind, int item, LAS float* scr, int lane) {
     const int nblk = N / 32, kb = item / nblk, nb = item % nblk, n0 = 32 * nb;
-    const int drow0 = kind == 0 ? n0 : (256 * (n0 >> 7) + (n0 & 127) + (kind == 2 ? 128 : 0));
+    const int drow0 = kind == 0 ? n0 : kind == 3 ? (512 * ((n0 & 2047) >> 7) + ((n0 >> 11) >> 1) * 256 + ((n0 >> 11) & 1) * 128 + (n0 & 127))
+                                   : (256 * (n0 >> 7) + (n0 & 127) + (kind == 2 ? 128 : 0));
     tr_item(W, K, N, WT, 64 * kb, n0, drow0, scr, lane);
 }
 __device__ __forceinline__ int t5_bucket(int rel) {
@@ -458,7 +492,7 @@
         r -= 4 * I_FFN;
         if (r < I_INE) { tr_matrix_item(a.in[I_WINE], D, IN_EVEN, (bf16_t*)(ws + WS_WINE), 0, r, scr, lane); continue; } r -= I_INE;
         if (r < I_SQ) { tr_matrix_item(a.in[I_WOUTE], D, D, (bf16_t*)(ws + WS_WOUTE), 0, r, scr, lane); continue; } r -= I_SQ;
-        if (r < I_INO) { tr_matrix_item(a.in[I_WINO], D, IN_ODD, (bf16_t*)(ws + WS_WINO), 0, r, scr, lane); continue; } r -= I_INO;
+        if (r < I_INO) { tr_matrix_item(a.in[I_WINO], D, IN_ODD, (bf16_t*)(ws + WS_WINO), 3, r, scr, lane); continue; } r -= I_INO;
         if (r < I_SQ) { tr_matrix_item(a.in[I_WOUTO], D, D, (bf16_t*)(ws + WS_WOUTO), 0, r, scr, lane); continue; } r -= I_SQ;
         if (r < I_SQ) { tr_matrix_item(a.in[I_WPG], D, D, (bf16_t*)(ws + WS_WPG), 0, r, scr, lane); continue; } r -= I_SQ;
         if (r < I_SQ) { tr_matrix_item(a.in[I_WPG] + (size_t)D * D, D, D, (bf16_t*)(ws + WS_WPG) + (size_t)D * D, 0, r, scr, lane); continue; } r -= I_SQ;
@@ -483,16 +517,16 @@
     }
 }
 
-__device__ __forceinline__ void ln_phase(float* X, bf16_t* XB, const float* g, const float* b, int vcu, int NGW) {
+__device__ __forceinline__ void ln_phase(const float* Z, float* X, bf16_t* XB, const float* g, const float* b, int vcu, int NGW) {
     int tid = threadIdx.x; asm volatile("" : "+v"(tid)); const int lane = tid & 63, wave = __builtin_amdgcn_readfirstlane(tid >> 6);
     const int gw = vcu * 8 + wave;
     f32x4 gv[8], bv[8];
 #pragma unroll
     for (int j = 0; j < 8; ++j) { gv[j] = *(const f32x4*)(g + (j * 64 + lane) * 4); bv[j] = *(const f32x4*)(b + (j * 64 + lane) * 4); }
     for (int row = gw; row < M; row += NGW) {
-        float* xr = X + (size_t)row * D; f32x4 v[8]; float s = 0.f;
-#pragma unroll
-        for (int j = 0; j < 8; ++j) { v[j] = *(const f32x4*)(xr + (j * 64 + lane) * 4); s += (v[j][0] + v[j][1]) + (v[j][2] + v[j][3]); }
+        float* xr = X + (size_t)row * D; const float* zr = Z + (size_t)row * D; f32x4 v[8]; float s = 0.f;
+#pragma unroll
+        for (int j = 0; j < 8; ++j) { v[j] = *(const f32x4*)(zr + (j * 64 + lane) * 4); s += (v[j][0] + v[j][1]) + (v[j][2] + v[j][3]); }
         const float mean = wave_sum(s) * (1.f / D); float s2 = 0.f;
 #pragma unroll
         for (int j = 0; j < 8; ++j) { v[j] = v[j] - mean; s2 += (v[j][0] * v[j][0] + v[j][1] * v[j][1]) + (v[j][2] * v[j][2] + v[j][3] * v[j][3]); }
@@ -671,11 +705,11 @@
 constexpr int N_SAMPLE_UNITS = NB_S * 3, N_PROMPT_UNITS = NB_P * NH * 8, N_UNITS = N_SAMPLE_UNITS + N_PROMPT_UNITS;
 }
 
-__device__ __forceinline__ void attn_phase(const Args& a, LAS unsigned char* lds) {
+__device__ __forceinline__ void attn_phase(const Args& a, LAS unsigned char* lds, int rep) {
     int tid = threadIdx.x; asm volatile("" : "+v"(tid)); const int lane = tid & 63, wave = __builtin_amdgcn_readfirstlane(tid >> 6);
     float lam;
     { const float p1 = a.in[I_LQ1][lane] * a.in[I_LK1][lane], p2 = a.in[I_LQ2][lane] * a.in[I_LK2][lane]; lam = __expf(wave_sum(p1)) - __expf(wave_sum(p2)) + LAM_INIT; }
-    unsigned* qhead = (unsigned*)(a.ws + WS_CTL) + CW_QATT;
+    unsigned* qhead = (unsigned*)(a.ws + WS_CTL) + CW_QATT + 64 * rep;
     volatile LAS unsigned* bc = (volatile LAS unsigned*)(lds + LDS_MISC + 64);
     for (;;) {
         if (tid == 0) *bc = atomicAdd(qhead, 1u);
@@ -688,53 +722,108 @@
     }
 }
 
+namespace hg {
+constexpr int SLOT = 21504, NSLOT = 5, OT = NSLOT * SLOT;
+__device__ __forceinline__ s16x4 trr(unsigned addr) { s16x4 r; asm volatile("ds_read_b64_tr_b16 %0, %1" : "=&v"(r) : "v"(addr) : "memory"); return r; }
+#define DPP_ROR(v, n) __builtin_bit_cast(float, __builtin_amdgcn_update_dpp(0, __builtin_bit_cast(int, v), 0x120 + (n), 0xf, 0xf, false))
+__device__ __forceinline__ float sum16(float x) { x += DPP_ROR(x, 8); x += DPP_ROR(x, 4); x += DPP_ROR(x, 2); x += DPP_ROR(x, 1); return x; }
+#undef DPP_ROR
+}
 __device__ __forceinline__ void hgrn_phase(const Args& a, LAS unsigned char* lds) {
-    int tid = threadIdx.x; asm volatile("" : "+v"(tid)); const int lane = tid & 63, wave = __builtin_amdgcn_readfirstlane(tid >> 6);
-    const bf16_t* Q2 = (const bf16_t*)(a.ws + WS_Q2); const bf16_t* KK = (const bf16_t*)(a.ws + WS_KK); const bf16_t* VV = (const bf16_t*)(a.ws + WS_VV); const bf16_t* GG = (const bf16_t*)(a.ws + WS_GG);
-    const float* FD = (const float*)(a.ws + WS_FD); bf16_t* MIX = (bf16_t*)(a.ws + WS_MIX);
-    LAS float* qs = (LAS float*)lds; LAS float* ks = qs + 2048; LAS float* fs = ks + 2048; LAS float* vs = fs + 2048; LAS float* red = vs + 2048;
-    const int e = tid & 127, dq = tid >> 7;
+    int tid = threadIdx.x; asm volatile("" : "+v"(tid)); const int lane = tid & 63, w = __builtin_amdgcn_readfirstlane(tid >> 6);
+    const int g = lane >> 4, el = lane & 15;
+    unsigned srcoff[5]; int dstoff[5];
+#pragma unroll
+    for (int i = 0; i < 5; ++i) { const int piece = 5 * (w & 3) + i, arr = piece >> 2, rg = piece & 3, row = 4 * rg + g;
+        const unsigned abase = arr == 0 ? 0u : arr == 1 ? (unsigned)(WS_KI - WS_QE) : arr == 2 ? (unsigned)(WS_KD - WS_QE) : arr == 3 ? (unsigned)(WS_VV - WS_QE) : (unsigned)(WS_GG - WS_QE);
+        srcoff[i] = abase + (unsigned)row * (D * 2) + (unsigned)((el ^ row) << 4); dstoff[i] = arr * 4096 + rg * 1024; }
+    const unsigned aq0 = (unsigned)(el * 256 + 8 * (g & 1)), aqx = (unsigned)(g >> 1);
+    const int tk = 4 * g + (el >> 2), pp = el & 3;
+    const unsigned atr = (unsigned)(tk * 256 + 8 * (pp & 1));
+    const int ftok = 4 * (w & 3) + g;
+    const f32x4 gn0 = *(const f32x4*)(a.in[I_HNG] + 8 * el), gn1 = *(const f32x4*)(a.in[I_HNG] + 8 * el + 4);
     for (int unit = blockIdx.x; unit < NB_P * HGH + NB_S * HGH; unit += gridDim.x) {
         const bool smp = unit >= NB_P * HGH; const int bh = smp ? unit - NB_P * HGH : unit; const int b = bh >> 4, h = bh & 15;
-        const int T = smp ? DSEQ : SEQ; const size_t row0 = smp ? (size_t)MP + (size_t)b * DSEQ : (size_t)b * SEQ;
-        float S[32];
-        if (smp) { const float* sp = a.in[I_SHG] + (((size_t)b * HGH + h) * 128 + 32 * dq) * 128 + e;
-#pragma unroll
-            for (int d = 0; d < 32; ++d) S[d] = sp[(size_t)d * 128]; }
+        const int NC = smp ? DSEQ / 16 : SEQ / 16; const size_t row0 = smp ? (size_t)MP + (size_t)b * DSEQ : (size_t)b * SEQ;
+        f32x4 S[8];
+        if (smp) { const float* sp = a.in[I_SHG] + (((size_t)b * HGH + h) * 128 + 4 * g) * 128 + 16 * w + el;
+#pragma unroll
+            for (int mt = 0; mt < 8; ++mt)
+#pragma unroll
+                for (int r = 0; r < 4; ++r) S[mt][r] = sp[(size_t)(16 * mt + r) * 128]; }
         else {
 #pragma unroll
-            for (int d = 0; d < 32; ++d) S[d] = 0.f; }
-        for (int t0 = 0; t0 < T; t0 += 16) {
-            { const int tt = tid >> 5, c4 = (tid & 31) * 4; const size_t off = (row0 + t0 + tt) * D + h * 128 + c4;
-              const u32x2 qw = *(const u32x2*)(Q2 + off), kw = *(const u32x2*)(KK + off), vw = *(const u32x2*)(VV + off); const f32x4 fv = *(const f32x4*)(FD + off);
-              *(LAS f32x4*)(qs + tt * 128 + c4) = (f32x4){bflo(qw.x), bfhi(qw.x), bflo(qw.y), bfhi(qw.y)};
-              *(LAS f32x4*)(ks + tt * 128 + c4) = (f32x4){bflo(kw.x), bfhi(kw.x), bflo(kw.y), bfhi(kw.y)};
-              *(LAS f32x4*)(vs + tt * 128 + c4) = (f32x4){bflo(vw.x), bfhi(vw.x), bflo(vw.y), bfhi(vw.y)};
-              *(LAS f32x4*)(fs + tt * 128 + c4) = fv; }
-            __syncthreads();
-#pragma unroll 2
-            for (int tt = 0; tt < 16; ++tt) { const float v = vs[tt * 128 + e]; float acc = 0.f;
-#pragma unroll
-                for (int dd = 0; dd < 32; dd += 4) { const f32x4 f4 = *(const LAS f32x4*)(fs + tt * 128 + 32 * dq + dd), k4 = *(const LAS f32x4*)(ks + tt * 128 + 32 * dq + dd), q4 = *(const LAS f32x4*)(qs + tt * 128 + 32 * dq + dd);
-#pragma unroll
-                    for (int i = 0; i < 4; ++i) { S[dd + i] = f4[i] * S[dd + i] + k4[i] * v; acc += q4[i] * S[dd + i]; } }
-                red[(tt * 4 + dq) * 128 + e] = acc; }
-            __syncthreads();
-            { const int tt = tid >> 5, c4 = (tid & 31) * 4; f32x4 ov = *(const LAS f32x4*)(red + (tt * 4 + 0) * 128 + c4);
-#pragma unroll
-              for (int q = 1; q < 4; ++q) ov += *(const LAS f32x4*)(red + (tt * 4 + q) * 128 + c4);
-              float ssq = (ov[0] * ov[0] + ov[1] * ov[1]) + (ov[2] * ov[2] + ov[3] * ov[3]);
-#pragma unroll
-              for (int sft = 1; sft < 32; sft <<= 1) ssq += __shfl_xor(ssq, sft);
-              const float rstd = 1.f / sqrtf(ssq * (1.f / 128) + LN_EPS);
-              const size_t off = (row0 + t0 + tt) * D + h * 128 + c4; const u32x2 gw = *(const u32x2*)(GG + off); const f32x4 gn = *(const f32x4*)(a.in[I_HNG] + c4);
-              const f32x4 gt = {bflo(gw.x), bfhi(gw.x), bflo(gw.y), bfhi(gw.y)}; const f32x4 r = ov * rstd * gn * gt;
-              u32x2 w; w.x = cvt_pk_bf16(r[0], r[1]); w.y = cvt_pk_bf16(r[2], r[3]); *(u32x2*)(MIX + off) = w; }
+            for (int mt = 0; mt < 8; ++mt) S[mt] = (f32x4){0.f, 0.f, 0.f, 0.f}; }
+        const unsigned char* ubase = a.ws + WS_QE + row0 * (D * 2) + (size_t)h * 256;
+        const float* ebase = (const float*)(a.ws + WS_EB) + (row0 >> 4) * D + h * 128 + (lane & 31) * 4;
+        bf16_t* obase = (bf16_t*)(a.ws + WS_MIX) + (row0 + ftok) * D + h * 128 + 8 * el;
+        asm volatile("s_waitcnt vmcnt(0)" ::: "memory");
+#pragma unroll
+        for (int mt = 0; mt < 8; ++mt) asm volatile("" : "+v"(S[mt]));
+#define HG_DMA(c, slotp) do { if (w < 4) { const int cc_ = (c) < NC ? (c) : NC - 1; const unsigned char* ub_ = ubase + (size_t)cc_ * (16 * D * 2);                     \
+        _Pragma("unroll") for (int i_ = 0; i_ < 5; ++i_) __builtin_amdgcn_global_load_lds((const unsigned*)(ub_ + srcoff[i_]), (LAS unsigned*)((slotp) + dstoff[i_]), 16, 0, 0);     \
+        if (w == 0) __builtin_amdgcn_global_load_lds((const unsigned*)(ebase + (size_t)cc_ * D), (LAS unsigned*)((slotp) + 20480), 16, 0, 0); } } while (0)
+        HG_DMA(0, lds); HG_DMA(1, lds + hg::SLOT); HG_DMA(2, lds + 2 * hg::SLOT);
+        int si = 0;
+#pragma unroll 1
+        for (int c = 0; c <= NC; ++c) {
+            if (w == 0) asm volatile("s_waitcnt vmcnt(12)" ::: "memory"); else if (w < 4) asm volatile("s_waitcnt vmcnt(10)" ::: "memory");
+            asm volatile("s_waitcnt lgkmcnt(0)" ::: "memory"); __builtin_amdgcn_s_barrier(); asm volatile("" ::: "memory");
+            { const int s3 = si + 3 >= hg::NSLOT ? si + 3 - hg::NSLOT : si + 3; HG_DMA(c + 3, lds + s3 * hg::SLOT); }
+            const LAS unsigned char* sl = lds + si * hg::SLOT; const unsigned slb = (unsigned)(size_t)sl;
+            if (c < NC) {
+                f32x4 oacc = {0.f, 0.f, 0.f, 0.f};
+                bf16x8 qf[4];
+#pragma unroll
+                for (int ks = 0; ks < 4; ++ks) { const unsigned c0 = (unsigned)(4 * ks) + aqx;
+                    const u32x2 lo = *(const LAS u32x2*)(sl + aq0 + (((c0) ^ (unsigned)el) << 4)), hi2 = *(const LAS u32x2*)(sl + aq0 + (((c0 + 2) ^ (unsigned)el) << 4));
+                    u32x4 qv = {lo.x, lo.y, hi2.x, hi2.y}; qf[ks] = __builtin_bit_cast(bf16x8, qv);
+                    u32x4 sv = {cvt_pk_bf16(S[2 * ks][0], S[2 * ks][1]), cvt_pk_bf16(S[2 * ks][2], S[2 * ks][3]), cvt_pk_bf16(S[2 * ks + 1][0], S[2 * ks + 1][1]), cvt_pk_bf16(S[2 * ks + 1][2], S[2 * ks + 1][3])};
+                    oacc = __builtin_amdgcn_mfma_f32_16x16x32_bf16(qf[ks], __builtin_bit_cast(bf16x8, sv), oacc, 0, 0, 0); }
+                f32x4 at = {0.f, 0.f, 0.f, 0.f};
+#pragma unroll
+                for (int ks = 0; ks < 4; ++ks) { const unsigned c0 = (unsigned)(4 * ks) + aqx;
+                    const u32x2 lo = *(const LAS u32x2*)(sl + 4096 + aq0 + (((c0) ^ (unsigned)el) << 4)), hi2 = *(const LAS u32x2*)(sl + 4096 + aq0 + (((c0 + 2) ^ (unsigned)el) << 4));
+                    u32x4 kv = {lo.x, lo.y, hi2.x, hi2.y};
+                    at = __builtin_amdgcn_mfma_f32_16x16x32_bf16(__builtin_bit_cast(bf16x8, kv), qf[ks], at, 0, 0, 0); }
+#pragma unroll
+                for (int r = 0; r < 4; ++r) at[r] = (4 * g + r <= el) ? at[r] : 0.f;
+                const s16x4 vt = hg::trr(slb + 12288 + atr + ((((unsigned)(2 * w) + (unsigned)(pp >> 1)) ^ (unsigned)tk) << 4));
+                s16x4 kt[8];
+#pragma unroll
+                for (int mt = 0; mt < 8; ++mt) kt[mt] = hg::trr(slb + 8192 + atr + ((((unsigned)(2 * mt) + (unsigned)(pp >> 1)) ^ (unsigned)tk) << 4));
+                asm volatile("s_waitcnt lgkmcnt(0)" ::: "memory"); __builtin_amdgcn_sched_barrier(0);
+                const bf16x8 vfr = {vt[0], vt[1], vt[2], vt[3], 0, 0, 0, 0};
+                { u32x4 av = {cvt_pk_bf16(at[0], at[1]), cvt_pk_bf16(at[2], at[3]), 0u, 0u};
+                  oacc = __builtin_amdgcn_mfma_f32_16x16x32_bf16(__builtin_bit_cast(bf16x8, av), vfr, oacc, 0, 0, 0); }
+#pragma unroll
+                for (int mt = 0; mt < 8; ++mt) { const f32x4 e4 = *(const LAS f32x4*)(sl + 20480 + (16 * mt + 4 * g) * 4);
+                    const bf16x8 kfr = {kt[mt][0], kt[mt][1], kt[mt][2], kt[mt][3], 0, 0, 0, 0};
+                    S[mt] = __builtin_amdgcn_mfma_f32_16x16x32_bf16(kfr, vfr, S[mt] * e4, 0, 0, 0); }
+                LAS float* ot = (LAS float*)(lds + hg::OT + (c & 1) * 8192) + (4 * g) * 128 + 16 * w + el;
+#pragma unroll
+                for (int r = 0; r < 4; ++r) ot[r * 128] = oacc[r];
+            }
+            if (w >= 4 && c > 0) {
+                const int sp = si == 0 ? hg::NSLOT - 1 : si - 1;
+                const LAS float* ot = (const LAS float*)(lds + hg::OT + ((c - 1) & 1) * 8192) + ftok * 128 + 8 * el;
+                const f32x4 o0 = *(const LAS f32x4*)ot, o1 = *(const LAS f32x4*)(ot + 4);
+                const u32x4 gw = *(const LAS u32x4*)(lds + sp * hg::SLOT + 16384 + ftok * 256 + ((el ^ ftok) << 4));
+                float ssq = (o0[0] * o0[0] + o0[1] * o0[1]) + (o0[2] * o0[2] + o0[3] * o0[3]) + (o1[0] * o1[0] + o1[1] * o1[1]) + (o1[2] * o1[2] + o1[3] * o1[3]);
+                ssq = hg::sum16(ssq); const float rstd = 1.f / sqrtf(ssq * (1.f / 128) + LN_EPS);
+                const f32x4 g0 = {bflo(gw.x), bfhi(gw.x), bflo(gw.y), bfhi(gw.y)}, g1 = {bflo(gw.z), bfhi(gw.z), bflo(gw.w), bfhi(gw.w)};
+                *(u32x4*)(obase + (size_t)(16 * (c - 1)) * D) = pg8::pack8(o0 * rstd * gn0 * g0, o1 * rstd * gn1 * g1);
+            }
+            si = si + 1 >= hg::NSLOT ? 0 : si + 1;
         }
-        { float* sp = a.out + (smp ? O_HGS : O_HGP) + (((size_t)b * HGH + h) * 128 + 32 * dq) * 128 + e;
-#pragma unroll
-          for (int d = 0; d < 32; ++d) sp[(size_t)d * 128] = S[d]; }
-        __syncthreads();
+#undef HG_DMA
+        asm volatile("s_waitcnt vmcnt(0)" ::: "memory");
+        { float* sp = a.out + (smp ? O_HGS : O_HGP) + (((size_t)b * HGH + h) * 128 + 4 * g) * 128 + 16 * w + el;
+#pragma unroll
+          for (int mt = 0; mt < 8; ++mt)
+#pragma unroll
+              for (int r = 0; r < 4; ++r) sp[(size_t)(16 * mt + r) * 128] = S[mt][r]; }
+        asm volatile("s_waitcnt vmcnt(0) lgkmcnt(0)" ::: "memory"); __builtin_amdgcn_s_barrier(); asm volatile("" ::: "memory");
     }
 }
 
@@ -745,11 +834,10 @@
     const int tid = threadIdx.x;
     const int G = gridDim.x; const int vcu = (G % 8 == 0) ? ((int)blockIdx.x % 8) * (G / 8) + (int)blockIdx.x / 8 : (int)blockIdx.x;
     const int NGW = G * 8;
-    unsigned char* ws = a.ws;
     for (int u = tid; u < 64; u += 512) ((LAS unsigned*)(lds + LDS_MISC))[u] = 0u;
     __syncthreads();
 #if MK_ONE_LAUNCH
-    XcdBarrier bar = xcd_barrier_post((unsigned*)(ws + WS_CTL) + CW_BAR, (volatile LAS unsigned*)(lds + LDS_MISC + 32));
+    XcdBarrier bar = xcd_barrier_post((unsigned*)(a.ws + WS_CTL) + CW_BAR, (volatile LAS unsigned*)(lds + LDS_MISC + 32));
 #define GRID_BAR() xcd_barrier(bar)
 #else
 #define GRID_BAR() do {} while (0)
@@ -761,9 +849,16 @@
 #define KIND(n) (((PHASE_MASK) >> (n)) & 1)
 #define IN(k) (lo <= (k) && (k) < hi)
 #define SEAM(k) do { if (IN(k) && IN((k) + 1)) GRID_BAR(); } while (0)
-    float* X = (float*)(ws + WS_X); bf16_t* XB = (bf16_t*)(ws + WS_XB); bf16_t* H = (bf16_t*)(ws + WS_H); bf16_t* MIX = (bf16_t*)(ws + WS_MIX); bf16_t* PU = (bf16_t*)(ws + WS_PU);
-
-    if (KIND(0) && IN(0)) { p0_prologue(a, lds, vcu, NGW); } SEAM(0);
+#define WSP(T, off) ((T*)(wsp_() + (off)))
+    auto wsp_ = [&]() -> unsigned char* { unsigned char* p_ = a.ws; asm volatile("" : "+s"(p_)); return p_; };
+#define X WSP(float, WS_X)
+#define XB WSP(bf16_t, WS_XB)
+#define H WSP(bf16_t, WS_H)
+#define MIX WSP(bf16_t, WS_MIX)
+#define PU WSP(bf16_t, WS_PU)
+#define Zb WSP(float, WS_Z)
+
+    if (KIND(0) && IN(0)) { for (int rep = 0; rep < REP_P0; ++rep) p0_prologue(a, lds, vcu, NGW); } SEAM(0);
 
 #pragma unroll
     for (int l = 0; l < 2; ++l) {
@@ -772,50 +867,57 @@
 #pragma unroll
         for (int j = 0; j < 2; ++j) {
             const int p = pb + 7 * j; const int s = 2 * l + j;
-            if (KIND(1) && IN(p)) { pg8::Gemm g{(l == 1 && j == 0) ? MIX : XB  , (const bf16_t*)(ws + WS_WGU) + (size_t)s * 2 * FF * D, M, 2 * FF, D}; pg8::StaticOrder S; S.init(M, 2 * FF, G, (int)blockIdx.x);
-                pg8::EpiFfnUp E{H}; pg8::gemm_phase<pg8::EpiFfnUp, pg8::StaticOrder, true, true>(lds, g, S, E); }
+            if (KIND(1) && IN(p)) { pg8::Gemm g{(l == 1 && j == 0) ? MIX : XB  , (const bf16_t*)(wsp_() + WS_WGU) + (size_t)s * 2 * FF * D, M, 2 * FF, D}; pg8::StaticOrder S; S.init(M, 2 * FF, G, (int)blockIdx.x);
+                pg8::EpiFfnUp E{H}; for (int rep = 0; rep < REP_UP; ++rep) pg8::gemm_phase<pg8::EpiFfnUp, pg8::StaticOrder, true, true>(lds, g, S, E); }
             SEAM(p);
-            if (KIND(2) && IN(p + 1)) { pg8::Gemm g{H, (const bf16_t*)(ws + WS_WD) + (size_t)s * D * FF, M, D, FF}; pg8::StaticOrder S; S.init(M, D, G, (int)blockIdx.x);
+            if (KIND(2) && IN(p + 1)) { pg8::Gemm g{H, (const bf16_t*)(wsp_() + WS_WD) + (size_t)s * D * FF, M, D, FF}; pg8::StaticOrder S; S.init(M, D, G, (int)blockIdx.x);
                 const bool first = (l == 0 && j == 0);
-                pg8::EpiResid E{first ? a.in[I_XP] : X, first ? a.in[I_XS] : X + (size_t)MP * D, X, ALPHA, 0.5f};
-                pg8::gemm_phase<pg8::EpiResid, pg8::StaticOrder, true, true>(lds, g, S, E); }
+                pg8::EpiResid E{first ? a.in[I_XP] : X, first ? a.in[I_XS] : X + (size_t)MP * D, Zb, ALPHA, 0.5f};
+                for (int rep = 0; rep < REP_DN; ++rep) pg8::gemm_phase<pg8::EpiResid, pg8::StaticOrder, true, true>(lds, g, S, E); }
             SEAM(p + 1);
-            if (KIND(3) && IN(p + 2)) ln_phase(X, XB, lng + (size_t)(2 * j) * D, lnb + (size_t)(2 * j) * D, vcu, NGW);
+            if (KIND(3) && IN(p + 2)) for (int rep = 0; rep < REP_LN; ++rep) ln_phase(Zb, X, XB, lng + (size_t)(2 * j) * D, lnb + (size_t)(2 * j) * D, vcu, NGW);
             SEAM(p + 2);
             if (j == 0) {
                 if (l == 0) {
-                    if (KIND(4) && IN(pb + 3)) { pg8::Gemm g{XB, (const bf16_t*)(ws + WS_WINE), M, IN_EVEN, D}; pg8::StaticOrder S; S.init(M, IN_EVEN, G, (int)blockIdx.x);
-                        pg8::EpiInEven E{(float*)(ws + WS_U), (bf16_t*)(ws + WS_QB), (bf16_t*)(ws + WS_KB), (bf16_t*)(ws + WS_VB), a.out + O_KP, a.out + O_KS, a.out + O_VP, a.out + O_VS};
-                        pg8::gemm_phase<pg8::EpiInEven, pg8::StaticOrder, true, true>(lds, g, S, E); }
+                    if (KIND(4) && IN(pb + 3)) { pg8::Gemm g{XB, (const bf16_t*)(wsp_() + WS_WINE), M, IN_EVEN, D}; pg8::StaticOrder S; S.init(M, IN_EVEN, G, (int)blockIdx.x);
+                        pg8::EpiInEven E{(float*)(wsp_() + WS_U), (bf16_t*)(wsp_() + WS_QB), (bf16_t*)(wsp_() + WS_KB), (bf16_t*)(wsp_() + WS_VB), a.out + O_KP, a.out + O_KS, a.out + O_VP, a.out + O_VS};
+                        for (int rep = 0; rep < REP_INE; ++rep) pg8::gemm_phase<pg8::EpiInEven, pg8::StaticOrder, true, true>(lds, g, S, E); }
                     SEAM(pb + 3);
-                    if (IN(pb + 4)) { if (KIND(5)) attn_phase(a, lds); if (KIND(6)) pool_phase(a, lds); }
+                    if (IN(pb + 4)) { if (KIND(5)) for (int rep = 0; rep < REP_ATT; ++rep) attn_phase(a, lds, rep); if (KIND(6)) for (int rep = 0; rep < REP_POOL; ++rep) pool_phase(a, lds); }
                     SEAM(pb + 4);
                 } else {
-                    if (KIND(7) && IN(pb + 3)) { pg8::Gemm g{XB, (const bf16_t*)(ws + WS_WINO), M, IN_ODD, D}; pg8::StaticOrder S; S.init(M, IN_ODD, G, (int)blockIdx.x);
-                        pg8::EpiInOdd E{(bf16_t*)(ws + WS_Q2), (bf16_t*)(ws + WS_KK), (bf16_t*)(ws + WS_VV), (bf16_t*)(ws + WS_GG), (float*)(ws + WS_FD), (const float*)(ws + WS_TAB + TAB_LB)};
+                    if (KIND(7) && IN(pb + 3)) { pg8::Gemm g{XB, (const bf16_t*)(wsp_() + WS_WINO), M, IN_ODD, D}; pg8::StaticOrder S; S.init(M, IN_ODD, G, (int)blockIdx.x);
+                        pg8::EpiInOdd E{wsp_(), (const float*)(wsp_() + WS_TAB + TAB_LB)};
                         pg8::gemm_phase<pg8::EpiInOdd, pg8::StaticOrder, true, true>(lds, g, S, E); }
                     SEAM(pb + 3);
-                    if (KIND(8) && IN(pb + 4)) hgrn_phase(a, lds);
+                    if (KIND(8) && IN(pb + 4)) for (int rep = 0; rep < REP_HG; ++rep) hgrn_phase(a, lds);
                     SEAM(pb + 4);
                 }
-                if (KIND(9) && IN(pb + 5)) { pg8::Gemm g{MIX, (const bf16_t*)(ws + (l == 0 ? WS_WOUTE : WS_WOUTO)), M, D, D}; pg8::StaticOrder S; S.init(M, D, G, (int)blockIdx.x);
-                    pg8::EpiResid E{X, X + (size_t)MP * D, X, ALPHA, 1.0f};
+                if (KIND(9) && IN(pb + 5)) { pg8::Gemm g{MIX, (const bf16_t*)(wsp_() + (l == 0 ? WS_WOUTE : WS_WOUTO)), M, D, D}; pg8::StaticOrder S; S.init(M, D, G, (int)blockIdx.x);
+                    pg8::EpiResid E{X, X + (size_t)MP * D, Zb, ALPHA, 1.0f};
                     pg8::gemm_phase<pg8::EpiResid, pg8::StaticOrder, true, true>(lds, g, S, E); }
                 SEAM(pb + 5);
-                if (KIND(3) && IN(pb + 6)) ln_phase(X, XB, lng + (size_t)1 * D, lnb + (size_t)1 * D, vcu, NGW);
+                if (KIND(3) && IN(pb + 6)) for (int rep = 0; rep < REP_LN; ++rep) ln_phase(Zb, X, XB, lng + (size_t)1 * D, lnb + (size_t)1 * D, vcu, NGW);
                 SEAM(pb + 6);
             }
         }
-        if (KIND(10) && IN(pb + 10)) { pg8::Gemm g{(const bf16_t*)(ws + WS_PB) + (size_t)l * M * PLE, (const bf16_t*)(ws + WS_WPU) + (size_t)l * D * PLE, M, D, PLE}; pg8::StaticOrder S; S.init(M, D, G, (int)blockIdx.x);
+        if (KIND(10) && IN(pb + 10)) { pg8::Gemm g{(const bf16_t*)(wsp_() + WS_PB) + (size_t)l * M * PLE, (const bf16_t*)(wsp_() + WS_WPU) + (size_t)l * D * PLE, M, D, PLE}; pg8::StaticOrder S; S.init(M, D, G, (int)blockIdx.x);
             pg8::EpiBf16 E{PU, D}; pg8::gemm_phase<pg8::EpiBf16, pg8::StaticOrder, true, true>(lds, g, S, E); }
         SEAM(pb + 10);
-        if (KIND(11) && IN(pb + 11)) { pg8::Gemm g{XB, (const bf16_t*)(ws + WS_WPG) + (size_t)l * D * D, M, D, D}; pg8::StaticOrder S; S.init(M, D, G, (int)blockIdx.x);
+        if (KIND(11) && IN(pb + 11)) { pg8::Gemm g{XB, (const bf16_t*)(wsp_() + WS_WPG) + (size_t)l * D * D, M, D, D}; pg8::StaticOrder S; S.init(M, D, G, (int)blockIdx.x);
             pg8::EpiPle E{X, MIX, PU, a.out + O_YP, a.out + O_YS, l == 1 ? 1 : 0};
             pg8::gemm_phase<pg8::EpiPle, pg8::StaticOrder, true, true>(lds, g, S, E); }
         SEAM(pb + 11);
     }
 #undef IN
 #undef SEAM
+#undef X
+#undef XB
+#undef H
+#undef MIX
+#undef PU
+#undef Zb
+#undef WSP
 }
 
 extern "C" void kernel_launch(void* const* d_in, const int* in_sizes, int n_in, void* d_out, int out_size, void* d_ws, size_t ws_size, hipStream_t stream) {
```
